# Performance work log

Hardware: AMD Instinct MI355X
Metric: run time of the kernel (lower is better)

The kernel has to match this reference:

```python
"""One inference step of a 1-layer hybrid decoder trunk with parallel head groups (Hymba-style).

Each layer: a single combined input projection whose columns are split between a Mamba-2 SSD
head group and a Gated DeltaNet head group; both read the same input. Each group has its own causal
depthwise conv, its own chunked causal scan and its own SiLU-gated RMSNorm. Outputs are concatenated
over head groups into ONE output projection, followed by the DeepNorm post-norm
x <- LayerNorm(ALPHA * x + out).

Inputs:
  x_prompt        (BATCH, SEQ, D_MODEL)        new sequences, positions 0..SEQ-1
  x_sample        (DEC_BATCH, DEC_SEQ, D_MODEL) new tokens at positions PAST_LEN..PAST_LEN+DEC_SEQ-1
  state_ssd       (DEPTH, DEC_BATCH, SSD_HEADS, SSD_HEAD_DIM, SSD_STATE)   SSD recurrent state
  state_ssd_conv  (DEPTH, DEC_BATCH, CONV_K-1, SSD_CONV_DIM)               last raw x/B/C rows
  state_gdn       (DEPTH, DEC_BATCH, GDN_HEADS, GDN_HEAD_DIM, GDN_HEAD_DIM) delta-rule state (k x v)
  state_gdn_conv  (DEPTH, DEC_BATCH, CONV_K-1, GDN_CONV_DIM)               last raw q/k/v rows
  weights (leading DEPTH axis).
Returns the tuple
  (y_prompt (BATCH,SEQ,D_MODEL), y_sample (DEC_BATCH,DEC_SEQ,D_MODEL),
   new_state_ssd_prompt (DEPTH,BATCH,SSD_HEADS,SSD_HEAD_DIM,SSD_STATE),
   new_state_ssd_conv_prompt (DEPTH,BATCH,CONV_K-1,SSD_CONV_DIM),
   new_state_gdn_prompt (DEPTH,BATCH,GDN_HEADS,GDN_HEAD_DIM,GDN_HEAD_DIM),
   new_state_gdn_conv_prompt (DEPTH,BATCH,CONV_K-1,GDN_CONV_DIM),
   new_state_ssd_sample, new_state_ssd_conv_sample, new_state_gdn_sample, new_state_gdn_conv_sample
   (same layouts with DEC_BATCH)).
"""
import math
import jax, jax.numpy as jnp
from jax import lax

D_MODEL = 4096
BATCH = 4
SEQ = 2048
DEPTH = 1
DEC_BATCH = 128
DEC_SEQ = 1

MIX_WIDTH = 2 * D_MODEL
SSD_WIDTH = MIX_WIDTH // 2
GDN_WIDTH = MIX_WIDTH - SSD_WIDTH
SSD_HEAD_DIM = 64
SSD_HEADS = SSD_WIDTH // SSD_HEAD_DIM
SSD_GROUPS = 8
SSD_HPG = SSD_HEADS // SSD_GROUPS
SSD_STATE = 128
SSD_CONV_DIM = SSD_WIDTH + 2 * SSD_GROUPS * SSD_STATE
GDN_HEAD_DIM = 128
GDN_HEADS = GDN_WIDTH // GDN_HEAD_DIM
GDN_QK_WIDTH = GDN_HEADS * GDN_HEAD_DIM
GDN_CONV_DIM = 2 * GDN_QK_WIDTH + GDN_WIDTH
CONV_K = 4
CHUNK = 64
D_IN_PROJ = SSD_WIDTH + SSD_CONV_DIM + SSD_HEADS + GDN_CONV_DIM + GDN_WIDTH + 2 * GDN_HEADS
ALPHA = (2 * DEPTH) ** 0.25
DEEPNORM_BETA = (8 * DEPTH) ** -0.25
NORM_EPS = 1e-6


def _split_points():
    sizes = [SSD_WIDTH, SSD_CONV_DIM, SSD_HEADS, GDN_CONV_DIM, GDN_WIDTH, GDN_HEADS, GDN_HEADS]
    pts, acc = [], 0
    for s in sizes[:-1]:
        acc += s
        pts.append(acc)
    return pts


def _causal_conv_silu(u, prev, w, b):
    L = u.shape[1]
    full = jnp.concatenate([prev.astype(u.dtype), u], axis=1)
    acc = full[:, 0:L] * w[0]
    for j in range(1, CONV_K):
        acc = acc + full[:, j:j + L] * w[j]
    if b is not None:
        acc = acc + b
    return jax.nn.silu(acc), full[:, L:]


def _to_chunks(a, q, nc):
    pad = nc * q - a.shape[1]
    a = jnp.pad(a, [(0, 0), (0, pad)] + [(0, 0)] * (a.ndim - 2))
    a = a.reshape((a.shape[0], nc, q) + a.shape[2:])
    return jnp.moveaxis(a, 1, 0)


def _from_chunks(ys, L):
    ys = jnp.moveaxis(ys, 0, 1)
    return ys.reshape((ys.shape[0], -1) + ys.shape[3:])[:, :L]


def _ssd_scan(xdt, dA, Bm, Cm, h0):
    L = xdt.shape[1]
    q = min(CHUNK, L)
    nc = -(-L // q)
    tri = jnp.tril(jnp.ones((q, q), bool))[None, :, :, None, None]

    def step(h, inp):
        xdt_c, dA_c, B_c, C_c = inp
        cum = jnp.cumsum(dA_c, axis=1)
        decay = jnp.exp(jnp.where(tri, cum[:, :, None] - cum[:, None, :], -jnp.inf))
        cb = jnp.einsum('btgn,bsgn->btsg', C_c, B_c)
        y = jnp.einsum('btsg,btsgh,bsghp->btghp', cb, decay, xdt_c)
        y = y + jnp.einsum('btgn,bghpn->btghp', C_c, h) * jnp.exp(cum)[..., None]
        last = cum[:, -1]
        w_s = jnp.exp(last[:, None] - cum)
        h = h * jnp.exp(last)[..., None, None] + jnp.einsum('bsgn,bsgh,bsghp->bghpn', B_c, w_s, xdt_c)
        return h, y

    hT, ys = lax.scan(step, h0, (_to_chunks(xdt, q, nc), _to_chunks(dA, q, nc),
                                 _to_chunks(Bm, q, nc), _to_chunks(Cm, q, nc)))
    return _from_chunks(ys, L), hT


def _gdn_scan(qh, kh, vh, g, beta, S0):
    L = qh.shape[1]
    q = min(CHUNK, L)
    nc = -(-L // q)
    tri = jnp.tril(jnp.ones((q, q), bool))
    tri_strict = jnp.tril(jnp.ones((q, q), bool), -1)
    eye = jnp.eye(q, dtype=jnp.float32)

    def step(S, inp):
        q_c, k_c, v_c, g_c, b_c = inp
        cum = jnp.cumsum(g_c, axis=1)
        cum_h = jnp.moveaxis(cum, 1, 2)
        b_h = jnp.moveaxis(b_c, 1, 2)
        decay = jnp.exp(jnp.where(tri, cum_h[..., :, None] - cum_h[..., None, :], -jnp.inf))
        kk = jnp.einsum('bthd,bshd->bhts', k_c, k_c)
        M = jnp.where(tri_strict, kk * decay * b_h[..., :, None], 0.0) + eye
        v_beta = jnp.einsum('bthd,bth->bhtd', v_c, b_c)
        k_beta = jnp.einsum('bthd,bth->bhtd', k_c, b_c * jnp.exp(cum))
        U = lax.linalg.triangular_solve(M, v_beta, left_side=True, lower=True)
        W = lax.linalg.triangular_solve(M, k_beta, left_side=True, lower=True)
        v_new = U - jnp.einsum('bhtk,bhkv->bhtv', W, S)
        qk = jnp.einsum('bthd,bshd->bhts', q_c, k_c) * decay
        o = (jnp.einsum('bthk,bhkv->bthv', q_c * jnp.exp(cum)[..., None], S)
             + jnp.einsum('bhts,bhsv->bthv', qk, v_new))
        last = cum_h[..., -1]
        S = (S * jnp.exp(last)[..., None, None]
             + jnp.einsum('bshk,bhs,bhsv->bhkv', k_c, jnp.exp(last[..., None] - cum_h), v_new))
        return S, o

    ST, os_ = lax.scan(step, S0, (_to_chunks(qh, q, nc), _to_chunks(kh, q, nc), _to_chunks(vh, q, nc),
                                  _to_chunks(g, q, nc), _to_chunks(beta, q, nc)))
    return _from_chunks(os_, L), ST


def _rms(x):
    return x * lax.rsqrt(jnp.mean(x * x, axis=-1, keepdims=True) + NORM_EPS)


def _l2norm(x):
    return x * lax.rsqrt(jnp.sum(x * x, axis=-1, keepdims=True) + NORM_EPS)


def _layernorm(x, g, b):
    xf = x.astype(jnp.float32)
    mu = jnp.mean(xf, axis=-1, keepdims=True)
    xc = xf - mu
    var = jnp.mean(xc * xc, axis=-1, keepdims=True)
    return (xc * lax.rsqrt(var + 1e-5) * g + b).astype(x.dtype)


def _layer(x, h_ssd, conv_ssd, s_gdn, conv_gdn, w_in, ssd_conv_w, ssd_conv_b, ssd_dt_bias, ssd_a_log,
           ssd_d, ssd_norm_w, gdn_conv_w, gdn_dt_bias, gdn_a_log, gdn_norm_w, w_out, ln_g, ln_b):
    f32 = jnp.float32
    Bsz, L, _ = x.shape
    proj = x @ w_in
    z_s, xbc, dt_raw, qkv, z_g, b_raw, a_raw = jnp.split(proj, _split_points(), axis=-1)

    xbc, conv_ssd_new = _causal_conv_silu(xbc, conv_ssd, ssd_conv_w, ssd_conv_b)
    xs, Bm, Cm = jnp.split(xbc.astype(f32), [SSD_WIDTH, SSD_WIDTH + SSD_GROUPS * SSD_STATE], axis=-1)
    xs = xs.reshape(Bsz, L, SSD_GROUPS, SSD_HPG, SSD_HEAD_DIM)
    Bm = Bm.reshape(Bsz, L, SSD_GROUPS, SSD_STATE)
    Cm = Cm.reshape(Bsz, L, SSD_GROUPS, SSD_STATE)
    dt = jax.nn.softplus(dt_raw.astype(f32) + ssd_dt_bias).reshape(Bsz, L, SSD_GROUPS, SSD_HPG)
    A = -jnp.exp(ssd_a_log.astype(f32)).reshape(SSD_GROUPS, SSD_HPG)
    h0 = h_ssd.astype(f32).reshape(Bsz, SSD_GROUPS, SSD_HPG, SSD_HEAD_DIM, SSD_STATE)
    y, h_new = _ssd_scan(xs * dt[..., None], dt * A, Bm, Cm, h0)
    y = y + xs * ssd_d.astype(f32).reshape(SSD_GROUPS, SSD_HPG)[..., None]
    u = y.reshape(Bsz, L, SSD_WIDTH) * jax.nn.silu(z_s.astype(f32))
    y_ssd = _rms(u.reshape(Bsz, L, SSD_GROUPS, -1)).reshape(Bsz, L, SSD_WIDTH) * ssd_norm_w

    qkv, conv_gdn_new = _causal_conv_silu(qkv, conv_gdn, gdn_conv_w, None)
    qg, kg, vg = jnp.split(qkv.astype(f32), [GDN_QK_WIDTH, 2 * GDN_QK_WIDTH], axis=-1)
    qg = _l2norm(qg.reshape(Bsz, L, GDN_HEADS, GDN_HEAD_DIM)) * (GDN_HEAD_DIM ** -0.5)
    kg = _l2norm(kg.reshape(Bsz, L, GDN_HEADS, GDN_HEAD_DIM))
    vg = vg.reshape(Bsz, L, GDN_HEADS, GDN_HEAD_DIM)
    beta = jax.nn.sigmoid(b_raw.astype(f32))
    g = -jnp.exp(gdn_a_log.astype(f32)) * jax.nn.softplus(a_raw.astype(f32) + gdn_dt_bias)
    o, s_new = _gdn_scan(qg, kg, vg, g, beta, s_gdn.astype(f32))
    zg = jax.nn.silu(z_g.astype(f32)).reshape(Bsz, L, GDN_HEADS, GDN_HEAD_DIM)
    y_gdn = (_rms(o) * gdn_norm_w * zg).reshape(Bsz, L, GDN_WIDTH)

    mix = jnp.concatenate([y_ssd, y_gdn], axis=-1).astype(x.dtype)
    out = mix @ w_out
    x_new = _layernorm(ALPHA * x + out, ln_g, ln_b)
    h_new = h_new.reshape(Bsz, SSD_HEADS, SSD_HEAD_DIM, SSD_STATE)
    return x_new, h_new, conv_ssd_new, s_new, conv_gdn_new


def setup_inputs(seed: int = 0) -> dict:
    key = jax.random.key(seed)
    ks = jax.random.split(key, 24)
    f32 = jnp.float32

    def nrm(k, shape, s):
        return s * jax.random.normal(k, shape, f32)

    def dt_bias(k, n):
        dt = jnp.exp(jax.random.uniform(k, (DEPTH, n), f32, math.log(1e-3), math.log(1e-1)))
        return dt + jnp.log(-jnp.expm1(-dt))

    def a_log(k, n):
        return jnp.log(jax.random.uniform(k, (DEPTH, n), f32, 1.0, 16.0))

    return {
        'x_prompt': nrm(ks[0], (BATCH, SEQ, D_MODEL), 1.0),
        'x_sample': nrm(ks[1], (DEC_BATCH, DEC_SEQ, D_MODEL), 1.0),
        'state_ssd': nrm(ks[2], (DEPTH, DEC_BATCH, SSD_HEADS, SSD_HEAD_DIM, SSD_STATE), 0.5),
        'state_ssd_conv': nrm(ks[3], (DEPTH, DEC_BATCH, CONV_K - 1, SSD_CONV_DIM), 1.0),
        'state_gdn': nrm(ks[4], (DEPTH, DEC_BATCH, GDN_HEADS, GDN_HEAD_DIM, GDN_HEAD_DIM), GDN_HEAD_DIM ** -0.5),
        'state_gdn_conv': nrm(ks[5], (DEPTH, DEC_BATCH, CONV_K - 1, GDN_CONV_DIM), 1.0),
        'w_in': nrm(ks[6], (DEPTH, D_MODEL, D_IN_PROJ), D_MODEL ** -0.5),
        'ssd_conv_w': nrm(ks[7], (DEPTH, CONV_K, SSD_CONV_DIM), CONV_K ** -0.5),
        'ssd_conv_b': nrm(ks[8], (DEPTH, SSD_CONV_DIM), 0.02),
        'ssd_dt_bias': dt_bias(ks[9], SSD_HEADS),
        'ssd_a_log': a_log(ks[10], SSD_HEADS),
        'ssd_d': 1.0 + nrm(ks[11], (DEPTH, SSD_HEADS), 0.1),
        'ssd_norm_w': 1.0 + nrm(ks[12], (DEPTH, SSD_WIDTH), 0.1),
        'gdn_conv_w': nrm(ks[13], (DEPTH, CONV_K, GDN_CONV_DIM), CONV_K ** -0.5),
        'gdn_dt_bias': dt_bias(ks[14], GDN_HEADS),
        'gdn_a_log': a_log(ks[15], GDN_HEADS),
        'gdn_norm_w': 1.0 + nrm(ks[16], (DEPTH, GDN_HEAD_DIM), 0.1),
        'w_out': nrm(ks[17], (DEPTH, MIX_WIDTH, D_MODEL), DEEPNORM_BETA * MIX_WIDTH ** -0.5),
        'ln_g': 1.0 + nrm(ks[18], (DEPTH, D_MODEL), 0.1),
        'ln_b': nrm(ks[19], (DEPTH, D_MODEL), 0.02),
    }


def reference(x_prompt, x_sample, state_ssd, state_ssd_conv, state_gdn, state_gdn_conv, w_in, ssd_conv_w,
              ssd_conv_b, ssd_dt_bias, ssd_a_log, ssd_d, ssd_norm_w, gdn_conv_w, gdn_dt_bias, gdn_a_log,
              gdn_norm_w, w_out, ln_g, ln_b):
    bp = x_prompt.shape[0]
    hp, hs = x_prompt, x_sample
    p_ssd, p_ssd_conv, p_gdn, p_gdn_conv = [], [], [], []
    s_ssd, s_ssd_conv, s_gdn, s_gdn_conv = [], [], [], []
    for l in range(DEPTH):
        wl = (w_in[l], ssd_conv_w[l], ssd_conv_b[l], ssd_dt_bias[l], ssd_a_log[l], ssd_d[l], ssd_norm_w[l],
              gdn_conv_w[l], gdn_dt_bias[l], gdn_a_log[l], gdn_norm_w[l], w_out[l], ln_g[l], ln_b[l])
        hp, a1, a2, a3, a4 = _layer(
            hp,
            jnp.zeros((bp, SSD_HEADS, SSD_HEAD_DIM, SSD_STATE), jnp.float32),
            jnp.zeros((bp, CONV_K - 1, SSD_CONV_DIM), x_prompt.dtype),
            jnp.zeros((bp, GDN_HEADS, GDN_HEAD_DIM, GDN_HEAD_DIM), jnp.float32),
            jnp.zeros((bp, CONV_K - 1, GDN_CONV_DIM), x_prompt.dtype),
            *wl)
        p_ssd.append(a1); p_ssd_conv.append(a2); p_gdn.append(a3); p_gdn_conv.append(a4)
        hs, b1, b2, b3, b4 = _layer(hs, state_ssd[l], state_ssd_conv[l], state_gdn[l], state_gdn_conv[l], *wl)
        s_ssd.append(b1); s_ssd_conv.append(b2); s_gdn.append(b3); s_gdn_conv.append(b4)
    return (hp, hs,
            jnp.stack(p_ssd), jnp.stack(p_ssd_conv), jnp.stack(p_gdn), jnp.stack(p_gdn_conv),
            jnp.stack(s_ssd), jnp.stack(s_ssd_conv), jnp.stack(s_gdn), jnp.stack(s_gdn_conv))
```

## Files before the change

### kernel.hip

```cpp
#include <hip/hip_runtime.h>
#include <cstdio>
#include <cstdint>

#ifndef PROBE_REP
#define PROBE_REP 0
#endif
#ifndef MK_FUSED
#define MK_FUSED 1
#endif

#define LAS __attribute__((address_space(3)))
typedef unsigned short bf16_t;
typedef short bf16x8 __attribute__((ext_vector_type(8)));
typedef float f32x4 __attribute__((ext_vector_type(4)));
typedef float f32x2v __attribute__((ext_vector_type(2)));
typedef unsigned u32x4 __attribute__((ext_vector_type(4)));
typedef unsigned u32x2 __attribute__((ext_vector_type(2)));

constexpr int DM = 4096, NTP = 8192, NTS = 128, NTOK = 8320, MPAD = 8448;
constexpr int NPROJ = 26752, P_LD = 26624, NPAD = 26880, MIXW = 8192, G_LD = 256;
constexpr int C_ZS = 0, C_XBC = 4096, C_QKV = 10240, C_ZG = 22528;
constexpr float ALPHA = 1.189207115002721f;
constexpr int LDS_BYTES = 163840;
constexpr int LDS_MISC = LDS_BYTES - 64;

constexpr size_t OFF_BAR = 0;
constexpr size_t OFF_XB  = 16384;
constexpr size_t OFF_WB  = OFF_XB  + (size_t)MPAD * DM * 2;
constexpr size_t OFF_WOB = OFF_WB  + (size_t)NPAD * DM * 2;
constexpr size_t OFF_P   = OFF_WOB + (size_t)DM * MIXW * 2;
constexpr size_t OFF_G32 = OFF_P   + (size_t)MPAD * P_LD * 2;
constexpr size_t OFF_MIX = OFF_G32 + (size_t)MPAD * G_LD * 4;
constexpr size_t OFF_U32 = OFF_MIX + (size_t)MPAD * MIXW * 2;
constexpr size_t OFF_R   = OFF_U32 + (size_t)MPAD * DM * 4;
constexpr size_t OFF_RPART = OFF_R + (size_t)MPAD * DM * 4;
constexpr size_t WS_END  = OFF_RPART + (size_t)16 * NTS * DM * 4;
constexpr int QCTR_WORD = 3584;

constexpr size_t O_YP = 0;
constexpr size_t O_YS = O_YP + (size_t)NTP * DM;
constexpr size_t O_SSD_P = O_YS + (size_t)NTS * DM;
constexpr size_t O_SSDC_P = O_SSD_P + (size_t)4 * 64 * 64 * 128;
constexpr size_t O_GDN_P = O_SSDC_P + (size_t)4 * 3 * 6144;
constexpr size_t O_GDNC_P = O_GDN_P + (size_t)4 * 32 * 128 * 128;
constexpr size_t O_SSD_S = O_GDNC_P + (size_t)4 * 3 * 12288;
constexpr size_t O_SSDC_S = O_SSD_S + (size_t)128 * 64 * 64 * 128;
constexpr size_t O_GDN_S = O_SSDC_S + (size_t)128 * 3 * 6144;
constexpr size_t O_GDNC_S = O_GDN_S + (size_t)128 * 32 * 128 * 128;

struct Params {
    const float* x_prompt; const float* x_sample; const float* state_ssd; const float* state_ssd_conv; const float* state_gdn; const float* state_gdn_conv;
    const float* w_in; const float* ssd_conv_w; const float* ssd_conv_b; const float* ssd_dt_bias; const float* ssd_a_log; const float* ssd_d; const float* ssd_norm_w;
    const float* gdn_conv_w; const float* gdn_dt_bias; const float* gdn_a_log; const float* gdn_norm_w; const float* w_out; const float* ln_g; const float* ln_b;
    float* out; unsigned char* ws;
};

__device__ __forceinline__ unsigned cvt_pk_bf16(float lo, float hi) { unsigned r; asm volatile("v_cvt_pk_bf16_f32 %0, %1, %2" : "=v"(r) : "v"(lo), "v"(hi)); return r; }
__device__ __forceinline__ float bf2f(bf16_t v) { return __uint_as_float(((unsigned)v) << 16); }
__device__ __forceinline__ bf16_t f2bf(float f) { unsigned u = __float_as_uint(f); u += 0x7FFFu + ((u >> 16) & 1u); return (bf16_t)(u >> 16); }
__device__ __forceinline__ float silu_f(float x) { return x / (1.f + __expf(-x)); }
__device__ __forceinline__ float sigmoid_f(float x) { return 1.f / (1.f + __expf(-x)); }
__device__ __forceinline__ float softplus_f(float x) { return x > 20.f ? x : log1pf(expf(x)); }
__device__ __forceinline__ f32x4 ldbf4(const bf16_t* p) { const u32x2 v = *(const u32x2*)p; f32x4 r; r[0] = __uint_as_float(v[0] << 16); r[1] = __uint_as_float(v[0] & 0xffff0000u); r[2] = __uint_as_float(v[1] << 16); r[3] = __uint_as_float(v[1] & 0xffff0000u); return r; }
__device__ __forceinline__ int opaque_tid() { int t = threadIdx.x; asm volatile("" : "+v"(t)); return t; }
__device__ __forceinline__ size_t tiled_off(int row, int col, int K) {
    const int r = row & 127, c = col & 63, st = (r >> 4) * 2 + (c >> 5), ob = (r & 15) * 64 + (c & 31) * 2;
    return ((size_t)(row >> 7) * (K >> 6) + (col >> 6)) * 8192 + ((st * 1024 + (ob ^ (((ob >> 9) & 1) << 5))) >> 1);
}
__device__ __forceinline__ float wave_sum(float v) {
#pragma unroll
    for (int m = 32; m >= 1; m >>= 1) v += __shfl_xor(v, m);
    return v;
}

#define XB_TMO      128
#define XB_XCNT(j)  (256  + 64 * (j))
#define XB_XSUB(j)  (1280 + 64 * (j))
#define XB_XGEN(j)  (2304 + 64 * (j))
#define XB_TOP      3328
#define XB_TOPGEN   3392
#define XCD_BAR_WORDS 3456
#define XB_SPIN_CAP (1u << 18)
__device__ __forceinline__ unsigned xb_ld(unsigned* p)              { return __hip_atomic_load(p, __ATOMIC_RELAXED, __HIP_MEMORY_SCOPE_AGENT); }
__device__ __forceinline__ unsigned xb_add(unsigned* p, unsigned v) { return __hip_atomic_fetch_add(p, v, __ATOMIC_RELAXED, __HIP_MEMORY_SCOPE_AGENT); }
__device__ __forceinline__ unsigned xb_xcc_id() { return (unsigned)__builtin_amdgcn_s_getreg((3 << 11) | 20) & 0xFu; }
#define XB_SPIN(cond, bar) do { unsigned _sp = 0; while (cond) { __builtin_amdgcn_s_sleep(1); \
    if ((++_sp & 255u) == 0u) { if (xb_ld(&(bar)[XB_TMO])) break; if (_sp > XB_SPIN_CAP) { atomicAdd(&(bar)[XB_TMO], 1u); break; } } } } while (0)
struct XcdBarrier { unsigned* bar; unsigned x; volatile LAS unsigned* st; };
__device__ __forceinline__ XcdBarrier xcd_barrier_post(unsigned* bar, volatile LAS unsigned* st) {
    XcdBarrier b; b.bar = bar; b.x = xb_xcc_id(); b.st = st;
    if (threadIdx.x == 0) (void)xb_add(&bar[XB_XCNT(b.x)], 1u);
    return b;
}
__device__ __forceinline__ void xcd_barrier_complete(unsigned* bar, unsigned x, unsigned& nloc, unsigned& nx) {
    const unsigned G = gridDim.x * gridDim.y * gridDim.z;
    unsigned sum, cnt, mine, sp = 0u;
    for (;;) {
        sum = 0u; cnt = 0u; mine = 0u;
#pragma unroll
        for (unsigned j = 0; j < 16; ++j) { const unsigned c = xb_ld(&bar[XB_XCNT(j)]); sum += c; cnt += (c > 0u) ? 1u : 0u; mine = (j == x) ? c : mine; }
        if (sum == G) break;
        __builtin_amdgcn_s_sleep(1);
        if ((++sp & 255u) == 0u) { if (xb_ld(&bar[XB_TMO])) break; if (sp > XB_SPIN_CAP) { atomicAdd(&bar[XB_TMO], 1u); break; } }
    }
    nloc = mine > 0u ? mine : 1u; nx = cnt > 0u ? cnt : 1u;
}
__device__ __forceinline__ void xcd_barrier(const XcdBarrier& b) {
    asm volatile("s_waitcnt vmcnt(0)" ::: "memory");
    __syncthreads();
    if (threadIdx.x == 0) {
        unsigned* bar = b.bar;
        __builtin_amdgcn_s_waitcnt(0);
        unsigned nloc = b.st[0], nx = b.st[1];
        if (nloc == 0u) { xcd_barrier_complete(bar, b.x, nloc, nx); b.st[0] = nloc; b.st[1] = nx; }
        const unsigned old = xb_add(&bar[XB_XSUB(b.x)], 1u);
        const unsigned gen = old / nloc;
        if (old + 1u == (gen + 1u) * nloc) {
            __builtin_amdgcn_fence(__ATOMIC_RELEASE, "agent");
            asm volatile("s_waitcnt vmcnt(0)" ::: "memory");
            const unsigned og = xb_add(&bar[XB_TOP], 1u);
            const unsigned tg = og / nx;
            if (og + 1u == (tg + 1u) * nx) xb_add(&bar[XB_TOPGEN], 1u);
            else XB_SPIN(xb_ld(&bar[XB_TOPGEN]) == tg, bar);
            __builtin_amdgcn_fence(__ATOMIC_ACQUIRE, "agent");
            xb_add(&bar[XB_XGEN(b.x)], 1u);
            asm volatile("s_waitcnt vmcnt(0)" ::: "memory");
        } else {
            XB_SPIN(xb_ld(&bar[XB_XGEN(b.x)]) == gen, bar);
            __builtin_amdgcn_fence(__ATOMIC_ACQUIRE, "agent");
            asm volatile("s_waitcnt vmcnt(0)" ::: "memory");
        }
    }
    __syncthreads();
}

namespace pg8 {
constexpr int BM = 256, BK = 64, HALF = 128, HTB = HALF * BK * 2, STAGE_BYTES = 8 * HTB, NXCD = 8, WGM = 8;
__host__ __device__ __forceinline__ int lds_byte(int r, int c) { const int st = (r >> 4) * 2 + (c >> 5), rr = r & 15, cc = c & 31, ob = rr * 64 + cc * 2; return st * 1024 + (ob ^ (((ob >> 9) & 1) << 5)); }
__host__ __device__ __forceinline__ void stage_rc(int b, int& R, int& C) { const int st = b / 1024, sb = b % 1024, swz = sb ^ (((sb >> 9) & 1) << 5); R = (st >> 1) * 16 + swz / 64; C = (st & 1) * 32 + (swz % 64) / 2; }
__host__ __device__ __forceinline__ int perm32(int rho) { const int n = rho >> 4, i = rho & 15; return 8 * (i >> 2) + 4 * n + (i & 3); }
struct Unit { int pm, pn; };
struct Gemm { const bf16_t* A; const bf16_t* Bt; int M, N, K; };
struct StaticOrder {
    int nM, nN, nwg, G, c; bool swapmn;
    __host__ __device__ void init(int M, int N, int G_, int c_, bool sw = false) { swapmn = sw; nM = (sw ? N : M) / BM; nN = (sw ? M : N) / BM; nwg = nM * nN; G = G_; c = c_; }
    __host__ __device__ bool next(int i, Unit& u) const {
        const long L = (long)i * G + c; if (L >= nwg) return false;
        int wgid = (int)L; { const int q = nwg / NXCD, r = nwg % NXCD, xcd = wgid % NXCD, off = wgid / NXCD; wgid = (xcd < r ? xcd * (q + 1) : r * (q + 1) + (xcd - r) * q) + off; }
        const int nig = WGM * nN, gid = wgid / nig, fm = gid * WGM, gsz = (nM - fm) < WGM ? (nM - fm) : WGM;
        const int a = fm + ((wgid % nig) % gsz), b = (wgid % nig) / gsz;
        u.pm = swapmn ? b : a; u.pn = swapmn ? a : b; return true;
    }
    __device__ __forceinline__ void a_ready(const Unit&) const {}
    __device__ __forceinline__ void done(const Unit&) const {}
};

struct EpiProj {
    static constexpr bool PERM = true, AFTER_DRAIN = false;
    bf16_t* P; float* G;
    __device__ __forceinline__ void operator()(const f32x4 (&acc)[2][2][4][2], const Unit& u, int wr, int wc, int fr, int fq) const {
        const int row0 = u.pm * BM + wr * 64 + fr;
        if (u.pn < 104) {
            const int col0 = u.pn * BM + wc * 32 + 8 * fq;
#pragma unroll
            for (int ai = 0; ai < 2; ++ai)
#pragma unroll
                for (int m = 0; m < 4; ++m) { bf16_t* rowp = P + (size_t)(row0 + ai * HALF + m * 16) * P_LD + col0;
#pragma unroll
                    for (int bj = 0; bj < 2; ++bj) { const f32x4 v0 = acc[ai][bj][m][0], v1 = acc[ai][bj][m][1];
                        u32x4 w; w[0] = cvt_pk_bf16(v0[0], v0[1]); w[1] = cvt_pk_bf16(v0[2], v0[3]); w[2] = cvt_pk_bf16(v1[0], v1[1]); w[3] = cvt_pk_bf16(v1[2], v1[3]);
                        *(u32x4*)(rowp + bj * HALF) = w; } }
        } else {
#pragma unroll
            for (int ai = 0; ai < 2; ++ai)
#pragma unroll
                for (int m = 0; m < 4; ++m) { float* rowp = G + (size_t)(row0 + ai * HALF + m * 16) * G_LD + wc * 32 + 8 * fq;
                    *(f32x4*)(rowp) = acc[ai][0][m][0]; *(f32x4*)(rowp + 4) = acc[ai][0][m][1]; }
        }
    }
};
struct EpiOut {
    static constexpr bool PERM = false, AFTER_DRAIN = false;
    float* R; const float* xp; const float* xs;
    __device__ __forceinline__ void operator()(const f32x4 (&acc)[2][2][4][2], const Unit& u, int wr, int wc, int fr, int fq) const {
        const int row0 = u.pm * BM + wr * 64 + fr, col0 = u.pn * BM + wc * 32 + 4 * fq;
#pragma unroll
        for (int ai = 0; ai < 2; ++ai)
#pragma unroll
            for (int m = 0; m < 4; ++m) { const int r = row0 + ai * HALF + m * 16;
                { const float* xr = xp + (size_t)r * DM; float* rr = R + (size_t)r * DM;
#pragma unroll
                    for (int bj = 0; bj < 2; ++bj)
#pragma unroll
                        for (int n = 0; n < 2; ++n) { const int c = col0 + bj * HALF + n * 16; const f32x4 xv = *(const f32x4*)(xr + c); *(f32x4*)(rr + c) = acc[ai][bj][m][n] + ALPHA * xv; } } }
    }
};

template <class Epi, class Sched, bool ALIGN_EPI = false, bool SP2 = false>
__device__ __forceinline__ void gemm_phase(LAS unsigned char* lds, const Gemm g, const Sched& S, const Epi& E) {
    const int tid = threadIdx.x, wid = __builtin_amdgcn_readfirstlane(tid >> 6), lane = tid & 63, wr = wid >> 2, wc = wid & 3, fr = lane & 15, fq = lane >> 4;
    const int K = g.K, nt = K / BK;
    unsigned voffA[2], voffB[2];
#pragma unroll
    for (int i = 0; i < 2; ++i) { voffA[i] = (unsigned)(tid * 16 + i * 8192); voffB[i] = voffA[i]; }
    const size_t kstep = (size_t)(HTB);
    const size_t hstep = (size_t)HALF * K * 2;
    const size_t tstep = 2 * hstep;
    const unsigned ldsw = (unsigned)wid * 1024u;
    const int aoff = lds_byte(wr * 64 + fr, fq * 8), boff = lds_byte(wc * 32 + fr, fq * 8);
#define PG8_SA(b, h) (((b) * 2 + (h)) * HTB)
#define PG8_SB(b, h) ((4 + (b) * 2 + (h)) * HTB)
#define PG8_STAGE(bufoff, gbase, voff) do { _Pragma("unroll") for (int _i = 0; _i < 2; ++_i) \
        __builtin_amdgcn_global_load_lds((const unsigned*)((const char*)(gbase) + (voff)[_i]), (LAS unsigned*)(lds + (bufoff) + ldsw + _i * 8192), 16, 0, 0); } while (0)
#define PG8_LDA(dst, b, h) do { _Pragma("unroll") for (int m = 0; m < 4; ++m) _Pragma("unroll") for (int k = 0; k < 2; ++k) dst[m][k] = *(const LAS bf16x8*)(lds + PG8_SA(b, h) + aoff + m * 2048 + k * 1024); } while (0)
#define PG8_LDB(dst, b, h) do { _Pragma("unroll") for (int n = 0; n < 2; ++n) _Pragma("unroll") for (int k = 0; k < 2; ++k) dst[n][k] = *(const LAS bf16x8*)(lds + PG8_SB(b, h) + boff + n * 2048 + k * 1024); } while (0)
#define PG8_MMA(ai, bj, At, Bt) do { __builtin_amdgcn_s_setprio(1); _Pragma("unroll") for (int m = 0; m < 4; ++m) _Pragma("unroll") for (int n = 0; n < 2; ++n) _Pragma("unroll") for (int k = 0; k < 2; ++k) \
        acc[ai][bj][m][n] = __builtin_amdgcn_mfma_f32_16x16x32_bf16(Bt[n][k], At[m][k], acc[ai][bj][m][n], 0, 0, 0); __builtin_amdgcn_s_setprio(0); } while (0)
#define PG8_WAIT_V(n) asm volatile("s_waitcnt vmcnt(" #n ")" ::: "memory")
#define PG8_WAIT_L(n) asm volatile("s_waitcnt lgkmcnt(" #n ")" ::: "memory")
#define PG8_BAR __builtin_amdgcn_s_barrier()
#define PG8_SCHED __builtin_amdgcn_sched_barrier(0)
    Unit cur, nxt; int ui = 0;
    if (!S.next(0, cur)) return;
    f32x4 acc[2][2][4][2];
#pragma unroll
    for (int a = 0; a < 2; ++a)
#pragma unroll
        for (int b = 0; b < 2; ++b)
#pragma unroll
            for (int m = 0; m < 4; ++m)
#pragma unroll
                for (int n = 0; n < 2; ++n) acc[a][b][m][n] = (f32x4){0.f, 0.f, 0.f, 0.f};
    bf16x8 At[4][2], B0[2][2], B1[2][2];
    const char* cA = (const char*)g.A + (size_t)cur.pm * tstep; const char* cB = (const char*)g.Bt + (size_t)cur.pn * tstep;
    S.a_ready(cur);
    if constexpr (SP2) {
        PG8_STAGE(PG8_SB(0, 0), cB, voffB); PG8_STAGE(PG8_SB(0, 1), cB + hstep, voffB); PG8_STAGE(PG8_SA(0, 0), cA, voffA); PG8_STAGE(PG8_SA(0, 1), cA + hstep, voffA);
        if (wr == 1) PG8_BAR;
        PG8_WAIT_V(2); PG8_BAR;
        PG8_STAGE(PG8_SB(1, 0), cB + kstep, voffB); PG8_STAGE(PG8_SA(1, 0), cA + kstep, voffA); PG8_STAGE(PG8_SB(1, 1), cB + hstep + kstep, voffB);
        PG8_WAIT_V(6); PG8_BAR;
    } else {
        PG8_STAGE(PG8_SB(0, 0), cB, voffB); PG8_STAGE(PG8_SA(0, 0), cA, voffA); PG8_STAGE(PG8_SB(0, 1), cB + hstep, voffB); PG8_STAGE(PG8_SA(0, 1), cA + hstep, voffA);
        if (wr == 1) PG8_BAR;
        PG8_WAIT_V(4); PG8_BAR;
        PG8_STAGE(PG8_SB(1, 0), cB + kstep, voffB); PG8_STAGE(PG8_SA(1, 0), cA + kstep, voffA); PG8_STAGE(PG8_SB(1, 1), cB + hstep + kstep, voffB);
        PG8_WAIT_V(6); PG8_BAR;
    }
    for (;;) {
        const bool has_next = S.next(ui + 1, nxt);
        const char* nA = has_next ? (const char*)g.A + (size_t)nxt.pm * tstep : cA; const char* nB = has_next ? (const char*)g.Bt + (size_t)nxt.pn * tstep : cB;
        for (int t = 0; t < nt; t += 2) {
            const bool last = (t == nt - 2);
            const char* a1 = cA + (size_t)(t + 1) * kstep;
            const char* a2 = last ? nA : cA + (size_t)(t + 2) * kstep; const char* b2 = last ? nB : cB + (size_t)(t + 2) * kstep;
            const char* a3 = a2 + kstep; const char* b3 = b2 + kstep;
            if (last && has_next) S.a_ready(nxt);
            if constexpr (SP2) {
            PG8_LDB(B0, 0, 0); PG8_LDB(B1, 0, 1); PG8_SCHED; PG8_LDA(At, 0, 0); PG8_STAGE(PG8_SA(1, 1), a1 + hstep, voffA);
            PG8_WAIT_V(8); PG8_WAIT_L(0); PG8_BAR; PG8_MMA(0, 0, At, B0); PG8_MMA(0, 1, At, B1); PG8_BAR; PG8_SCHED;
            PG8_LDA(At, 0, 1); PG8_STAGE(PG8_SB(0, 0), b2, voffB); PG8_STAGE(PG8_SB(0, 1), b2 + hstep, voffB); PG8_STAGE(PG8_SA(0, 0), a2, voffA);
            PG8_WAIT_V(8); PG8_WAIT_L(0); PG8_BAR; PG8_MMA(1, 0, At, B0); PG8_MMA(1, 1, At, B1); PG8_BAR; PG8_SCHED;
            PG8_LDB(B0, 1, 0); PG8_LDB(B1, 1, 1); PG8_SCHED; PG8_LDA(At, 1, 0); PG8_STAGE(PG8_SA(0, 1), a2 + hstep, voffA);
            PG8_WAIT_V(8); PG8_WAIT_L(0); PG8_BAR; PG8_MMA(0, 0, At, B0); PG8_MMA(0, 1, At, B1); PG8_BAR; PG8_SCHED;
            PG8_LDA(At, 1, 1); PG8_STAGE(PG8_SB(1, 0), b3, voffB); PG8_STAGE(PG8_SB(1, 1), b3 + hstep, voffB); PG8_STAGE(PG8_SA(1, 0), a3, voffA);
            PG8_WAIT_V(8); PG8_WAIT_L(0); PG8_BAR; PG8_MMA(1, 0, At, B0); PG8_MMA(1, 1, At, B1); PG8_BAR; PG8_SCHED;
            } else {
            PG8_LDB(B0, 0, 0); PG8_SCHED; PG8_LDA(At, 0, 0); PG8_STAGE(PG8_SA(1, 1), a1 + hstep, voffA);
            PG8_WAIT_L(8); PG8_BAR; PG8_WAIT_L(0); PG8_MMA(0, 0, At, B0); PG8_BAR; PG8_SCHED;
            PG8_LDB(B1, 0, 1); PG8_STAGE(PG8_SB(0, 0), b2, voffB);
            PG8_BAR; PG8_WAIT_L(0); PG8_MMA(0, 1, At, B1); PG8_BAR;
            PG8_LDA(At, 0, 1); PG8_STAGE(PG8_SA(0, 0), a2, voffA);
            PG8_BAR; PG8_WAIT_L(0); PG8_MMA(1, 0, At, B0); PG8_BAR; PG8_SCHED;
            PG8_STAGE(PG8_SB(0, 1), b2 + hstep, voffB);
            PG8_WAIT_V(6); PG8_BAR; PG8_MMA(1, 1, At, B1); PG8_BAR;
            PG8_LDB(B0, 1, 0); PG8_SCHED; PG8_LDA(At, 1, 0); PG8_STAGE(PG8_SA(0, 1), a2 + hstep, voffA);
            PG8_WAIT_L(8); PG8_BAR; PG8_WAIT_L(0); PG8_MMA(0, 0, At, B0); PG8_BAR; PG8_SCHED;
            PG8_LDB(B1, 1, 1); PG8_STAGE(PG8_SB(1, 0), b3, voffB);
            PG8_BAR; PG8_WAIT_L(0); PG8_MMA(0, 1, At, B1); PG8_BAR;
            PG8_LDA(At, 1, 1); PG8_STAGE(PG8_SA(1, 0), a3, voffA);
            PG8_BAR; PG8_WAIT_L(0); PG8_MMA(1, 0, At, B0); PG8_BAR; PG8_SCHED;
            PG8_STAGE(PG8_SB(1, 1), b3 + hstep, voffB);
            PG8_WAIT_V(6); PG8_BAR; PG8_MMA(1, 1, At, B1); PG8_BAR;
            }
        }
        if constexpr (ALIGN_EPI) { if (wr == 0) PG8_BAR; }
        if constexpr (!Epi::AFTER_DRAIN) { E(acc, cur, wr, wc, fr, fq); S.done(cur); }
        if (!has_next) break;
#pragma unroll
        for (int a = 0; a < 2; ++a)
#pragma unroll
            for (int b = 0; b < 2; ++b)
#pragma unroll
                for (int m = 0; m < 4; ++m)
#pragma unroll
                    for (int n = 0; n < 2; ++n) acc[a][b][m][n] = (f32x4){0.f, 0.f, 0.f, 0.f};
        cur = nxt; cA = nA; cB = nB; ++ui;
        if constexpr (ALIGN_EPI) { if (wr == 1) PG8_BAR; }
    }
    PG8_WAIT_V(0);
    if constexpr (!ALIGN_EPI) { if (wr == 0) PG8_BAR; }
    PG8_BAR;
#undef PG8_SA
#undef PG8_SB
#undef PG8_STAGE
#undef PG8_LDA
#undef PG8_LDB
#undef PG8_MMA
#undef PG8_WAIT_V
#undef PG8_WAIT_L
#undef PG8_BAR
#undef PG8_SCHED
}
}

template <bool REMAP, bool PERM>
__device__ __forceinline__ void tconv(const float* __restrict__ src, int ldsrc, bf16_t* __restrict__ dst, int K, int ntn, LAS unsigned char* lds) {
    LAS unsigned* T = (LAS unsigned*)lds;
    const int tid = threadIdx.x, nkt = K / 128, total = nkt * ntn;
    for (int tile = blockIdx.x; tile < total; tile += gridDim.x) {
        const int nt = tile / nkt, kt = tile - nt * nkt, n0 = nt * 64, k0 = kt * 128;
        int on0 = n0; bool zero = false;
        if (REMAP) { if (n0 < 10240) on0 = n0; else if (n0 < 26624) on0 = n0 + 64; else if (n0 < 26688) on0 = n0 - 26624 + 10240; else if (n0 < 26752) on0 = n0; else zero = true; }
#pragma unroll
        for (int i = 0; i < 2; ++i) {
            const int rp = (tid >> 4) + 32 * i, c4 = tid & 15;
            f32x4 v0 = (f32x4){0.f, 0.f, 0.f, 0.f}, v1 = v0;
            if (!zero) { const float* s = src + (size_t)(k0 + 2 * rp) * ldsrc + on0 + c4 * 4; v0 = *(const f32x4*)s; v1 = *(const f32x4*)(s + ldsrc); }
#pragma unroll
            for (int j = 0; j < 4; ++j) T[(c4 * 4 + j) * 65 + rp] = cvt_pk_bf16(v0[j], v1[j]);
        }
        __syncthreads();
#pragma unroll
        for (int i = 0; i < 2; ++i) {
            const int n = (tid >> 4) + 32 * i, kc = tid & 15;
            u32x4 v; v[0] = T[n * 65 + kc * 4]; v[1] = T[n * 65 + kc * 4 + 1]; v[2] = T[n * 65 + kc * 4 + 2]; v[3] = T[n * 65 + kc * 4 + 3];
            int nn = n0 + n;
            if (PERM) { const int x = nn & 31; nn = (nn & ~31) + 16 * ((x >> 2) & 1) + 4 * (x >> 3) + (x & 3); }
            *(u32x4*)(dst + tiled_off(nn, k0 + kc * 8, K)) = v;
        }
        __syncthreads();
    }
}
__device__ __forceinline__ void phase_convert(const Params& p, LAS unsigned char* lds) {
    bf16_t* Xb = (bf16_t*)(p.ws + OFF_XB);
    const size_t n8 = (size_t)MPAD * DM / 8;
    for (size_t i = (size_t)blockIdx.x * 512 + threadIdx.x; i < n8; i += (size_t)gridDim.x * 512) {
        const size_t e = i * 8; const int row = (int)(e / DM);
        f32x4 a = (f32x4){0.f, 0.f, 0.f, 0.f}, b = a;
        if (row < NTP) { a = *(const f32x4*)(p.x_prompt + e); b = *(const f32x4*)(p.x_prompt + e + 4); }
        else if (row < NTOK) { const size_t e2 = e - (size_t)NTP * DM; a = *(const f32x4*)(p.x_sample + e2); b = *(const f32x4*)(p.x_sample + e2 + 4); }
        u32x4 o; o[0] = cvt_pk_bf16(a[0], a[1]); o[1] = cvt_pk_bf16(a[2], a[3]); o[2] = cvt_pk_bf16(b[0], b[1]); o[3] = cvt_pk_bf16(b[2], b[3]);
        *(u32x4*)(Xb + tiled_off(row, (int)(e - (size_t)row * DM), DM)) = o;
    }
    { u32x4* mz = (u32x4*)((bf16_t*)(p.ws + OFF_MIX) + (size_t)NTOK * MIXW); const size_t nz = (size_t)(MPAD - NTOK) * MIXW / 8;
      for (size_t i = (size_t)blockIdx.x * 512 + threadIdx.x; i < nz; i += (size_t)gridDim.x * 512) mz[i] = (u32x4){0u, 0u, 0u, 0u}; }
    tconv<true, true>(p.w_in, NPROJ, (bf16_t*)(p.ws + OFF_WB), DM, NPAD / 64, lds);
    tconv<false, false>(p.w_out, DM, (bf16_t*)(p.ws + OFF_WOB), MIXW, DM / 64, lds);
}

constexpr int N_GDN_P = 128, N_SSD_P = 128, N_GDN_S = 4096, N_SSD_S = 8192, N_ITEMS = N_GDN_P + N_SSD_P + N_GDN_S + N_SSD_S;
constexpr int GA_LD = 388, GO_LD = 132, SA_LD = 324, SY_LD = 68;

template <bool SAMPLE>
__device__ __forceinline__ void gdn_item(const Params& p, LAS unsigned char* lds, const int b, const int h) {
    LAS float* act = (LAS float*)lds;
    LAS float* tok = (LAS float*)(lds + 64 * GA_LD * 4);
    LAS float* obuf = (LAS float*)(lds + 64 * GA_LD * 4 + 1024);
    const bf16_t* P = (const bf16_t*)(p.ws + OFF_P); const float* G = (const float*)(p.ws + OFF_G32); bf16_t* MIX = (bf16_t*)(p.ws + OFF_MIX);
    const int tid = opaque_tid(), w = tid >> 6, lane = tid & 63, dgrp = lane >> 4, ecol = w * 16 + (lane & 15);
    float s[32];
    if (SAMPLE) { const float* S0 = p.state_gdn + (size_t)(b * 32 + h) * 16384;
#pragma unroll
        for (int i = 0; i < 32; ++i) s[i] = S0[(dgrp * 32 + i) * 128 + ecol]; }
    else {
#pragma unroll
        for (int i = 0; i < 32; ++i) s[i] = 0.f; }
    const int T = SAMPLE ? 1 : 64, NC = SAMPLE ? 1 : 32;
    const size_t rowbase = SAMPLE ? (size_t)(NTP + b) : (size_t)b * 2048;
    const float Aneg = -expf(p.gdn_a_log[h]), dtb = p.gdn_dt_bias[h];
    float* convout = p.out + (SAMPLE ? O_GDNC_S : O_GDNC_P);
    for (int c = 0; c < NC; ++c) {
        const int t0 = c * 64;
        for (int idx = tid; idx < T * 96; idx += 512) {
            const int t = idx / 96, cq = idx - t * 96, col = cq * 4, ch = (col >> 7) * 4096 + h * 128 + (col & 127);
            f32x4 a = (f32x4){0.f, 0.f, 0.f, 0.f};
#pragma unroll
            for (int j = 0; j < 4; ++j) {
                const f32x4 wv = *(const f32x4*)(p.gdn_conv_w + j * 12288 + ch);
                f32x4 rv = (f32x4){0.f, 0.f, 0.f, 0.f};
                if (SAMPLE) { if (j < 3) rv = *(const f32x4*)(p.state_gdn_conv + ((size_t)b * 3 + j) * 12288 + ch); else rv = ldbf4(P + rowbase * P_LD + C_QKV + ch);
                    if (j >= 1) *(f32x4*)(convout + ((size_t)b * 3 + (j - 1)) * 12288 + ch) = rv; }
                else { const int tt = t0 + t - 3 + j; if (tt >= 0) rv = ldbf4(P + (rowbase + tt) * P_LD + C_QKV + ch);
                    if (j == 3 && c == 31 && t >= 61) *(f32x4*)(convout + ((size_t)b * 3 + (t - 61)) * 12288 + ch) = rv; }
                a += wv * rv;
            }
            f32x4 o; o[0] = silu_f(a[0]); o[1] = silu_f(a[1]); o[2] = silu_f(a[2]); o[3] = silu_f(a[3]);
            *(LAS f32x4*)(act + t * GA_LD + col) = o;
        }
        __syncthreads();
#pragma unroll 1
        for (int r = 0; r < 8; ++r) { const int t = w * 8 + r; if (t < T) {
            LAS float* ar = act + t * GA_LD;
            const float q0 = ar[lane], q1 = ar[64 + lane], k0 = ar[128 + lane], k1 = ar[192 + lane];
            const float sq = wave_sum(q0 * q0 + q1 * q1), sk = wave_sum(k0 * k0 + k1 * k1);
            const float rq = rsqrtf(sq + 1e-6f) * 0.08838834764831845f, rk = rsqrtf(sk + 1e-6f);
            ar[lane] = q0 * rq; ar[64 + lane] = q1 * rq; ar[128 + lane] = k0 * rk; ar[192 + lane] = k1 * rk; } }
        if (tid < T) { const size_t row = rowbase + t0 + tid; const float araw = G[row * G_LD + 96 + h], braw = G[row * G_LD + 64 + h];
            tok[tid * 2] = sigmoid_f(braw); tok[tid * 2 + 1] = expf(Aneg * softplus_f(araw + dtb)); }
        __syncthreads();
#pragma unroll 1
        for (int t = 0; t < T; ++t) {
            LAS float* ar = act + t * GA_LD;
            const float beta = tok[t * 2], eg = tok[t * 2 + 1];
            float kk[32], qq[32];
#pragma unroll
            for (int i = 0; i < 8; ++i) { const f32x4 kv = *(LAS f32x4*)(ar + 128 + dgrp * 32 + i * 4); kk[4 * i] = kv[0]; kk[4 * i + 1] = kv[1]; kk[4 * i + 2] = kv[2]; kk[4 * i + 3] = kv[3]; }
            float ks = 0.f;
#pragma unroll
            for (int i = 0; i < 32; ++i) ks += kk[i] * s[i];
            ks += __shfl_xor(ks, 16); ks += __shfl_xor(ks, 32);
            const float vnew = beta * (ar[256 + ecol] - eg * ks);
#pragma unroll
            for (int i = 0; i < 8; ++i) { const f32x4 qv = *(LAS f32x4*)(ar + dgrp * 32 + i * 4); qq[4 * i] = qv[0]; qq[4 * i + 1] = qv[1]; qq[4 * i + 2] = qv[2]; qq[4 * i + 3] = qv[3]; }
            float o = 0.f;
#pragma unroll
            for (int i = 0; i < 32; ++i) { s[i] = eg * s[i] + kk[i] * vnew; o += qq[i] * s[i]; }
            o += __shfl_xor(o, 16); o += __shfl_xor(o, 32);
            if (dgrp == 0) obuf[t * GO_LD + ecol] = o;
        }
        __syncthreads();
#pragma unroll 1
        for (int r = 0; r < 8; ++r) { const int t = w * 8 + r; if (t < T) {
            const float o0 = obuf[t * GO_LD + lane], o1 = obuf[t * GO_LD + 64 + lane];
            const float rs = rsqrtf(wave_sum(o0 * o0 + o1 * o1) * (1.f / 128.f) + 1e-6f);
            const size_t row = rowbase + t0 + t;
            const float z0 = bf2f(P[row * P_LD + C_ZG + h * 128 + lane]), z1 = bf2f(P[row * P_LD + C_ZG + h * 128 + 64 + lane]);
            MIX[tiled_off((int)row, 4096 + h * 128 + lane, MIXW)] = f2bf(o0 * rs * p.gdn_norm_w[lane] * silu_f(z0));
            MIX[tiled_off((int)row, 4096 + h * 128 + 64 + lane, MIXW)] = f2bf(o1 * rs * p.gdn_norm_w[64 + lane] * silu_f(z1)); } }
        __syncthreads();
    }
    float* So = p.out + (SAMPLE ? O_GDN_S : O_GDN_P) + (size_t)(b * 32 + h) * 16384;
#pragma unroll
    for (int i = 0; i < 32; ++i) So[(dgrp * 32 + i) * 128 + ecol] = s[i];
}

template <bool SAMPLE>
__device__ __forceinline__ void ssd_item(const Params& p, LAS unsigned char* lds, const int b, const int h) {
    LAS float* act = (LAS float*)lds;
    LAS float* tok = (LAS float*)(lds + 64 * SA_LD * 4);
    LAS float* ybuf = (LAS float*)(lds + 64 * SA_LD * 4 + 1024);
    const bf16_t* P = (const bf16_t*)(p.ws + OFF_P); const float* G = (const float*)(p.ws + OFF_G32); float* U = (float*)(p.ws + OFF_U32);
    const int tid = opaque_tid(), w = tid >> 6, lane = tid & 63, pp = w * 8 + (lane >> 3), nch = lane & 7, g = h >> 3;
    float hs[16];
    if (SAMPLE) { const float* H0 = p.state_ssd + ((size_t)(b * 64 + h) * 64 + pp) * 128;
#pragma unroll
        for (int i = 0; i < 4; ++i) { const f32x4 v = *(const f32x4*)(H0 + i * 32 + nch * 4); hs[4 * i] = v[0]; hs[4 * i + 1] = v[1]; hs[4 * i + 2] = v[2]; hs[4 * i + 3] = v[3]; } }
    else {
#pragma unroll
        for (int i = 0; i < 16; ++i) hs[i] = 0.f; }
    const int T = SAMPLE ? 1 : 64, NC = SAMPLE ? 1 : 32;
    const size_t rowbase = SAMPLE ? (size_t)(NTP + b) : (size_t)b * 2048;
    const float Aneg = -expf(p.ssd_a_log[h]), dtb = p.ssd_dt_bias[h], Dh = p.ssd_d[h];
    float* convout = p.out + (SAMPLE ? O_SSDC_S : O_SSDC_P);
    for (int c = 0; c < NC; ++c) {
        const int t0 = c * 64;
        for (int idx = tid; idx < T * 80; idx += 512) {
            const int t = idx / 80, cq = idx - t * 80, col = cq * 4;
            const int ch = col < 64 ? h * 64 + col : (col < 192 ? 4096 + g * 128 + (col - 64) : 5120 + g * 128 + (col - 192));
            const bool wr_state = (col < 64) || ((h & 7) == 0);
            f32x4 a = *(const f32x4*)(p.ssd_conv_b + ch);
#pragma unroll
            for (int j = 0; j < 4; ++j) {
                const f32x4 wv = *(const f32x4*)(p.ssd_conv_w + j * 6144 + ch);
                f32x4 rv = (f32x4){0.f, 0.f, 0.f, 0.f};
                if (SAMPLE) { if (j < 3) rv = *(const f32x4*)(p.state_ssd_conv + ((size_t)b * 3 + j) * 6144 + ch); else rv = ldbf4(P + rowbase * P_LD + C_XBC + ch);
                    if (j >= 1 && wr_state) *(f32x4*)(convout + ((size_t)b * 3 + (j - 1)) * 6144 + ch) = rv; }
                else { const int tt = t0 + t - 3 + j; if (tt >= 0) rv = ldbf4(P + (rowbase + tt) * P_LD + C_XBC + ch);
                    if (j == 3 && c == 31 && t >= 61 && wr_state) *(f32x4*)(convout + ((size_t)b * 3 + (t - 61)) * 6144 + ch) = rv; }
                a += wv * rv;
            }
            f32x4 o; o[0] = silu_f(a[0]); o[1] = silu_f(a[1]); o[2] = silu_f(a[2]); o[3] = silu_f(a[3]);
            *(LAS f32x4*)(act + t * SA_LD + col) = o;
        }
        if (tid < T) { const size_t row = rowbase + t0 + tid; const float dt = softplus_f(G[row * G_LD + h] + dtb);
            tok[tid * 2] = dt; tok[tid * 2 + 1] = expf(dt * Aneg); }
        __syncthreads();
#pragma unroll 1
        for (int t = 0; t < T; ++t) {
            LAS float* ar = act + t * SA_LD;
            const float dt = tok[t * 2], eA = tok[t * 2 + 1];
            const float xdt = ar[pp] * dt;
            float y = 0.f;
#pragma unroll
            for (int i = 0; i < 4; ++i) { const f32x4 bv = *(LAS f32x4*)(ar + 64 + i * 32 + nch * 4), cv = *(LAS f32x4*)(ar + 192 + i * 32 + nch * 4);
#pragma unroll
                for (int j = 0; j < 4; ++j) { hs[4 * i + j] = eA * hs[4 * i + j] + xdt * bv[j]; y += cv[j] * hs[4 * i + j]; } }
            y += __shfl_xor(y, 1); y += __shfl_xor(y, 2); y += __shfl_xor(y, 4);
            if (nch == 0) ybuf[t * SY_LD + pp] = y;
        }
        __syncthreads();
        for (int idx = tid; idx < T * 64; idx += 512) { const int t = idx >> 6, q = idx & 63; const size_t row = rowbase + t0 + t;
            const float z = bf2f(P[row * P_LD + C_ZS + h * 64 + q]);
            U[row * DM + h * 64 + q] = (ybuf[t * SY_LD + q] + act[t * SA_LD + q] * Dh) * silu_f(z); }
        __syncthreads();
    }
    float* Ho = p.out + (SAMPLE ? O_SSD_S : O_SSD_P) + ((size_t)(b * 64 + h) * 64 + pp) * 128;
#pragma unroll
    for (int i = 0; i < 4; ++i) { f32x4 v; v[0] = hs[4 * i]; v[1] = hs[4 * i + 1]; v[2] = hs[4 * i + 2]; v[3] = hs[4 * i + 3]; *(f32x4*)(Ho + i * 32 + nch * 4) = v; }
}

typedef __bf16 bf16x2_t __attribute__((ext_vector_type(2)));
typedef short bf16x4 __attribute__((ext_vector_type(4)));
__device__ __forceinline__ unsigned pk_bf16(float lo, float hi) { const f32x2v v = {lo, hi}; return __builtin_bit_cast(unsigned, __builtin_convertvector(v, bf16x2_t)); }
__device__ __forceinline__ bf16x8 pack2(const f32x4 lo, const f32x4 hi) { u32x4 r; r[0] = pk_bf16(lo[0], lo[1]); r[1] = pk_bf16(lo[2], lo[3]); r[2] = pk_bf16(hi[0], hi[1]); r[3] = pk_bf16(hi[2], hi[3]); return __builtin_bit_cast(bf16x8, r); }
__device__ __forceinline__ bf16x8 ld_perm(const LAS bf16_t* rowp, int q) { const u32x2 a = *(const LAS u32x2*)(rowp + 4 * q), b = *(const LAS u32x2*)(rowp + 16 + 4 * q); u32x4 r; r[0] = a[0]; r[1] = a[1]; r[2] = b[0]; r[3] = b[1]; return __builtin_bit_cast(bf16x8, r); }
__device__ __forceinline__ bf16x8 ld_nat(const LAS bf16_t* rowp, int q) { return *(const LAS bf16x8*)(rowp + 8 * q); }
#define MFMA16(a, b, c) __builtin_amdgcn_mfma_f32_16x16x32_bf16((a), (b), (c), 0, 0, 0)

#define BAR_LDS() do { asm volatile("s_waitcnt lgkmcnt(0)" ::: "memory"); __builtin_amdgcn_s_barrier(); asm volatile("" ::: "memory"); } while (0)
#define WAIT_VM0() asm volatile("s_waitcnt vmcnt(0)" ::: "memory")
#define LDP(base, off) __builtin_bit_cast(bf16x8, (u32x4){(*(const LAS u32x2*)((base) + (off)))[0], (*(const LAS u32x2*)((base) + (off)))[1], (*(const LAS u32x2*)((base) + (off) + 16))[0], (*(const LAS u32x2*)((base) + (off) + 16))[1]})
__device__ __forceinline__ float blo(unsigned v) { return __uint_as_float(v << 16); }
__device__ __forceinline__ float bhi(unsigned v) { return __uint_as_float(v & 0xffff0000u); }
__device__ __forceinline__ void dma_raw(LAS unsigned char* lds_raw, const bf16_t* P, const bf16_t* zsrc, const size_t rowbase, const int t0, const int c0, const int c1, const int c2, const int w, const int lane) {
#pragma unroll
    for (int kk = 0; kk < 7; ++kk) {
        int k = w + 8 * kk; k = k > 50 ? 50 : k;
        int seg = 4 * k + (lane >> 4); seg = seg > 200 ? 200 : seg;
        const int row = seg / 3, sec = seg - row * 3, tt = t0 - 3 + row;
        const bf16_t* src = tt >= 0 ? P + (rowbase + tt) * P_LD + (sec == 0 ? c0 : (sec == 1 ? c1 : c2)) : zsrc;
        __builtin_amdgcn_global_load_lds((const unsigned*)(src + (lane & 15) * 8), (LAS unsigned*)(lds_raw + k * 1024), 16, 0, 0);
    }
}
__device__ __forceinline__ float reduce16(float (&v)[16], const int lane) {
#pragma unroll
    for (int i = 0; i < 8; ++i) { const bool up = (lane & 32) != 0; const float send = up ? v[i] : v[i + 8], keep = up ? v[i + 8] : v[i]; v[i] = keep + __shfl_xor(send, 32); }
#pragma unroll
    for (int i = 0; i < 4; ++i) { const bool up = (lane & 16) != 0; const float send = up ? v[i] : v[i + 4], keep = up ? v[i + 4] : v[i]; v[i] = keep + __shfl_xor(send, 16); }
#pragma unroll
    for (int i = 0; i < 2; ++i) { const bool up = (lane & 8) != 0; const float send = up ? v[i] : v[i + 2], keep = up ? v[i + 2] : v[i]; v[i] = keep + __shfl_xor(send, 8); }
    { const bool up = (lane & 4) != 0; const float send = up ? v[0] : v[1], keep = up ? v[1] : v[0]; v[0] = keep + __shfl_xor(send, 4); }
    v[0] += __shfl_xor(v[0], 2); v[0] += __shfl_xor(v[0], 1);
    return v[0];
}

constexpr int GL_RAW = 0, GL_QA = 52224, GL_KA = 69632, GL_OB = GL_KA  , GL_KAT = 87040, GL_WL = 105472, GL_AB = 122880, GL_QK = 132096,
              GL_ADT = 141312, GL_TF = 145408, GL_TOK = 147456, GL_SSQ = 148480, GL_LAST = 148992, GL_WTS = 149056;
__device__ __forceinline__ void gdn_chunk_item(const Params& p, LAS unsigned char* lds, const int b, const int h) {
    const bf16_t* P = (const bf16_t*)(p.ws + OFF_P); const float* G = (const float*)(p.ws + OFF_G32); bf16_t* MIX = (bf16_t*)(p.ws + OFF_MIX);
    const bf16_t* zsrc = (const bf16_t*)(p.ws + OFF_XB) + (size_t)NTOK * DM;
    const size_t rowbase = (size_t)b * 2048;
    const float Aneg = -expf(p.gdn_a_log[h]), dtb = p.gdn_dt_bias[h];
    const int c0 = C_QKV + h * 128, c1 = C_QKV + 4096 + h * 128, c2 = C_QKV + 8192 + h * 128;
    f32x4 Sacc[8];
#pragma unroll
    for (int j = 0; j < 8; ++j) Sacc[j] = (f32x4){0.f, 0.f, 0.f, 0.f};
    float g_araw = 0.f, g_braw = 0.f;
    {
        const int tid = opaque_tid(), lane = tid & 63, w = __builtin_amdgcn_readfirstlane(tid >> 6);
        for (int i = tid; i < (9216 * 2) / 4; i += 512) ((LAS unsigned*)(lds + GL_AB))[i] = 0u;
        for (int i = tid; i < 1536; i += 512) { const int j = i / 384, cc = i - j * 384; ((LAS float*)(lds + GL_WTS))[i] = p.gdn_conv_w[j * 12288 + (cc >> 7) * 4096 + h * 128 + (cc & 127)]; }
        dma_raw(lds + GL_RAW, P, zsrc, rowbase, 0, c0, c1, c2, w, lane);
        if (w == 0) { g_araw = G[(rowbase + lane) * G_LD + 96 + h]; g_braw = G[(rowbase + lane) * G_LD + 64 + h]; }
    }
#pragma unroll 1
    for (int c = 0; c < 32; ++c) {
        const int t0 = c * 64;
        WAIT_VM0(); BAR_LDS();
        {
            const int tid = opaque_tid(), lane = tid & 63, w = tid >> 6;
            const LAS unsigned char* rawl = lds + GL_RAW + (8 * w) * 768 + lane * 4; const LAS float* wts = (const LAS float*)(lds + GL_WTS) + 2 * lane;
            float ssv[16];
#pragma unroll
            for (int sec = 0; sec < 2; ++sec) {
                f32x2v wj[4];
#pragma unroll
                for (int j = 0; j < 4; ++j) wj[j] = *(const LAS f32x2v*)(wts + j * 384 + sec * 128);
                float x0[11], x1[11];
#pragma unroll
                for (int rr = 0; rr < 11; ++rr) { const unsigned u = *(const LAS unsigned*)(rawl + rr * 768 + sec * 256); x0[rr] = blo(u); x1[rr] = bhi(u); }
                unsigned pk[8];
#pragma unroll
                for (int t = 0; t < 8; ++t) {
                    const float a0 = silu_f(wj[0][0] * x0[t] + wj[1][0] * x0[t + 1] + wj[2][0] * x0[t + 2] + wj[3][0] * x0[t + 3]);
                    const float a1 = silu_f(wj[0][1] * x1[t] + wj[1][1] * x1[t + 1] + wj[2][1] * x1[t + 2] + wj[3][1] * x1[t + 3]);
                    ssv[2 * t + sec] = a0 * a0 + a1 * a1; pk[t] = pk_bf16(a0, a1);
                    *(LAS unsigned*)(lds + (sec == 0 ? GL_QA : GL_KA) + ((8 * w + t) * 136 + 2 * lane) * 2) = pk[t];
                }
                if (sec == 1) {
                    u32x4 ke, ko;
#pragma unroll
                    for (int t2 = 0; t2 < 4; ++t2) { ke[t2] = (pk[2 * t2] & 0xffffu) | (pk[2 * t2 + 1] << 16); ko[t2] = (pk[2 * t2] >> 16) | (pk[2 * t2 + 1] & 0xffff0000u); }
                    *(LAS u32x4*)(lds + GL_KAT + ((2 * lane) * 72 + 8 * w) * 2) = ke; *(LAS u32x4*)(lds + GL_KAT + ((2 * lane + 1) * 72 + 8 * w) * 2) = ko;
                }
            }
            const float tot = reduce16(ssv, lane);
            if ((lane & 3) == 0) ((LAS float*)(lds + GL_SSQ))[16 * w + (lane >> 2)] = tot;
            if (c == 31 && w == 7) {
                float* convout = p.out + O_GDNC_P + (size_t)b * 3 * 12288 + h * 128 + 2 * lane;
#pragma unroll
                for (int j = 0; j < 3; ++j)
#pragma unroll
                    for (int sec = 0; sec < 3; ++sec) { const unsigned u = *(const LAS unsigned*)(lds + GL_RAW + ((64 + j) * 3 + sec) * 256 + lane * 4); *(f32x2v*)(convout + j * 12288 + sec * 4096) = (f32x2v){blo(u), bhi(u)}; }
            }
        }
        BAR_LDS();
        {
            const int tid = opaque_tid(), lane = tid & 63;
            if ((tid >> 6) == 0) {
                const LAS float* ssq = (const LAS float*)(lds + GL_SSQ);
                float cs = Aneg * softplus_f(g_araw + dtb); const float beta = sigmoid_f(g_braw);
                if (c < 31) { const size_t row = rowbase + t0 + 64 + lane; g_araw = G[row * G_LD + 96 + h]; g_braw = G[row * G_LD + 64 + h]; }
#pragma unroll
                for (int d = 1; d < 64; d <<= 1) { const float n = __shfl_up(cs, d); if (lane >= d) cs += n; }
                f32x4 tv; tv[0] = rsqrtf(ssq[lane * 2] + 1e-6f) * 0.08838834764831845f; tv[1] = rsqrtf(ssq[lane * 2 + 1] + 1e-6f); tv[2] = beta; tv[3] = cs;
                ((LAS f32x4*)(lds + GL_TOK))[lane] = tv; if (lane == 63) *(LAS float*)(lds + GL_LAST) = cs;
            }
        }
        BAR_LDS();
        {
            const int tid = opaque_tid(), w = tid >> 6, lane = tid & 63, r = lane & 15, q = lane >> 4;
#pragma unroll 1
            for (int job = w; job < 20; job += 8) {
                const int tj = job < 10 ? job : job - 10; const bool isQK = job >= 10;
                const int ti = tj >= 6 ? 3 : (tj >= 3 ? 2 : (tj >= 1 ? 1 : 0)), si = tj - (ti * (ti + 1)) / 2;
                const LAS bf16_t* Ab = (const LAS bf16_t*)(lds + (isQK ? GL_QA : GL_KA)) + (ti * 16 + r) * 136 + 8 * q; const LAS bf16_t* Bb = (const LAS bf16_t*)(lds + GL_KA) + (si * 16 + r) * 136 + 8 * q;
                f32x4 acc = (f32x4){0.f, 0.f, 0.f, 0.f};
#pragma unroll
                for (int kk = 0; kk < 4; ++kk) acc = MFMA16(*(const LAS bf16x8*)(Ab + kk * 32), *(const LAS bf16x8*)(Bb + kk * 32), acc);
                const int s = si * 16 + r; const f32x4 ts = ((const LAS f32x4*)(lds + GL_TOK))[s];
                const LAS f32x4* tq = (const LAS f32x4*)(lds + GL_TOK) + ti * 16 + 4 * q;
                float val[4];
#pragma unroll
                for (int reg = 0; reg < 4; ++reg) { const int t = ti * 16 + 4 * q + reg; const f32x4 tt = tq[reg]; const float dec = __expf(tt[3] - ts[3]);
                    val[reg] = isQK ? (s <= t ? acc[reg] * tt[0] * ts[1] * dec : 0.f) : (s < t ? -(acc[reg] * tt[1] * ts[1] * tt[2] * dec) : 0.f); }
                LAS bf16_t* dst = (LAS bf16_t*)(lds + (isQK ? GL_QK : GL_AB)) + (ti * 16 + 4 * q) * 72 + s;
                const bool diagKK = (!isQK) && (ti == si);
#pragma unroll
                for (int reg = 0; reg < 4; ++reg) dst[reg * 72] = diagKK ? (bf16_t)0 : (bf16_t)(pk_bf16(val[reg], 0.f) & 0xffffu);
                if (diagKK) *(LAS f32x4*)((LAS float*)(lds + GL_ADT) + (ti * 16 + r) * 16 + 4 * q) = (f32x4){val[0], val[1], val[2], val[3]};
            }
        }
        BAR_LDS();
        {
            const int tid = opaque_tid(), w = tid >> 6, lane = tid & 63, r = lane & 15, q = lane >> 4;
            if (w < 4) {
                const LAS float* A = (const LAS float*)(lds + GL_ADT) + w * 256;
                float tr[16];
#pragma unroll
                for (int j = 15; j >= 0; --j) { float v = (j == r) ? 1.f : 0.f;
#pragma unroll
                    for (int k = j + 1; k < 16; ++k) v += tr[k] * A[j * 16 + k];
                    tr[j] = v; }
                const float s0 = q == 0 ? tr[0] : (q == 1 ? tr[4] : (q == 2 ? tr[8] : tr[12])), s1 = q == 0 ? tr[1] : (q == 1 ? tr[5] : (q == 2 ? tr[9] : tr[13]));
                const float s2 = q == 0 ? tr[2] : (q == 1 ? tr[6] : (q == 2 ? tr[10] : tr[14])), s3 = q == 0 ? tr[3] : (q == 1 ? tr[7] : (q == 2 ? tr[11] : tr[15]));
                u32x2 tv; tv[0] = pk_bf16(s0, s1); tv[1] = pk_bf16(s2, s3); ((LAS u32x2*)(lds + GL_TF))[w * 64 + lane] = tv;
            }
        }
        BAR_LDS();
        f32x4 U[4];
        {
            const int tid = opaque_tid(), w = tid >> 6, lane = tid & 63, r = lane & 15, q = lane >> 4, E = w * 16 + r;
            const LAS f32x4* tq = (const LAS f32x4*)(lds + GL_TOK) + 4 * q;
            const LAS bf16_t* RvE = (const LAS bf16_t*)(lds + GL_RAW) + ((4 * q) * 3 + 2) * 128 + E; const LAS bf16_t* KaE = (const LAS bf16_t*)(lds + GL_KA) + (4 * q) * 136 + E;
            const LAS bf16_t* AbR = (const LAS bf16_t*)(lds + GL_AB) + r * 72 + 4 * q;
            const LAS u32x2* TfL = (const LAS u32x2*)(lds + GL_TF) + lane;
            LAS bf16_t* WlE = (LAS bf16_t*)(lds + GL_WL) + (4 * q) * 136 + E;
            const LAS float* wv = (const LAS float*)(lds + GL_WTS) + 256 + E;
            const float w0 = wv[0], w1 = wv[384], w2 = wv[768], w3 = wv[1152];
            u32x4 XU[2], XW[2];
            XU[0] = XU[1] = XW[0] = XW[1] = (u32x4){0u, 0u, 0u, 0u};
#pragma unroll
            for (int i = 0; i < 4; ++i) {
                f32x4 au, aw; float xr[7];
#pragma unroll
                for (int k = 0; k < 7; ++k) xr[k] = bf2f(RvE[(16 * i + k) * 384]);
#pragma unroll
                for (int reg = 0; reg < 4; ++reg) { const f32x4 tt = tq[16 * i + reg];
                    au[reg] = silu_f(w0 * xr[reg] + w1 * xr[reg + 1] + w2 * xr[reg + 2] + w3 * xr[reg + 3]) * tt[2]; aw[reg] = bf2f(KaE[(16 * i + reg) * 136]) * (tt[1] * tt[2] * __expf(tt[3])); }
                if (i >= 1) { const bf16x8 a = LDP(AbR, 16 * i * 72); au = MFMA16(a, __builtin_bit_cast(bf16x8, XU[0]), au); aw = MFMA16(a, __builtin_bit_cast(bf16x8, XW[0]), aw); }
                if (i == 3) { const bf16x8 a = LDP(AbR, 48 * 72 + 32); au = MFMA16(a, __builtin_bit_cast(bf16x8, XU[1]), au); aw = MFMA16(a, __builtin_bit_cast(bf16x8, XW[1]), aw); }
                const u32x2 tf = TfL[i * 64]; const u32x4 ta = (u32x4){tf[0], tf[1], 0u, 0u};
                const u32x4 yu = (u32x4){pk_bf16(au[0], au[1]), pk_bf16(au[2], au[3]), 0u, 0u}, yw = (u32x4){pk_bf16(aw[0], aw[1]), pk_bf16(aw[2], aw[3]), 0u, 0u};
                const f32x4 z4 = (f32x4){0.f, 0.f, 0.f, 0.f};
                const f32x4 xu = MFMA16(__builtin_bit_cast(bf16x8, ta), __builtin_bit_cast(bf16x8, yu), z4), xw = MFMA16(__builtin_bit_cast(bf16x8, ta), __builtin_bit_cast(bf16x8, yw), z4);
                U[i] = xu;
                XU[i >> 1][2 * (i & 1)] = pk_bf16(xu[0], xu[1]); XU[i >> 1][2 * (i & 1) + 1] = pk_bf16(xu[2], xu[3]);
                XW[i >> 1][2 * (i & 1)] = pk_bf16(xw[0], xw[1]); XW[i >> 1][2 * (i & 1) + 1] = pk_bf16(xw[2], xw[3]);
#pragma unroll
                for (int reg = 0; reg < 4; ++reg) WlE[(16 * i + reg) * 136] = (bf16_t)(pk_bf16(-xw[reg], 0.f) & 0xffffu);
            }
        }
        BAR_LDS();
        u32x4 zreg[2];
        {
            const int tid = opaque_tid(), lane = tid & 63, w = __builtin_amdgcn_readfirstlane(tid >> 6);
#pragma unroll
            for (int it = 0; it < 2; ++it) { const int idx = tid + it * 512; zreg[it] = *(const u32x4*)(P + (rowbase + t0 + (idx >> 4)) * P_LD + C_ZG + h * 128 + (idx & 15) * 8); }
            if (c < 31) dma_raw(lds + GL_RAW, P, zsrc, rowbase, t0 + 64, c0, c1, c2, w, lane);
        }
        {
            const int tid = opaque_tid(), w = tid >> 6, lane = tid & 63, r = lane & 15, q = lane >> 4, E = w * 16 + r;
            const LAS f32x4* tq = (const LAS f32x4*)(lds + GL_TOK) + 4 * q;
            const LAS bf16_t* WlR = (const LAS bf16_t*)(lds + GL_WL) + r * 136 + 4 * q; const LAS bf16_t* QaR = (const LAS bf16_t*)(lds + GL_QA) + r * 136 + 4 * q;
            const LAS bf16_t* QkR = (const LAS bf16_t*)(lds + GL_QK) + r * 72 + 4 * q; const LAS bf16_t* KtR = (const LAS bf16_t*)(lds + GL_KAT) + r * 72 + 4 * q;
            LAS bf16_t* obE = (LAS bf16_t*)(lds + GL_OB) + (4 * q) * 136 + E;
            bf16x8 Sb[4];
#pragma unroll
            for (int kp = 0; kp < 4; ++kp) Sb[kp] = pack2(Sacc[2 * kp], Sacc[2 * kp + 1]);
            const float last = *(const LAS float*)(lds + GL_LAST);
            f32x4 vn[4], oo[4], vs[4];
#pragma unroll
            for (int i = 0; i < 4; ++i) { f32x4 acc = U[i];
#pragma unroll
                for (int kp = 0; kp < 4; ++kp) acc = MFMA16(LDP(WlR, 16 * i * 136 + 32 * kp), Sb[kp], acc);
                vn[i] = acc; }
#pragma unroll
            for (int i = 0; i < 4; ++i) { f32x4 acc = (f32x4){0.f, 0.f, 0.f, 0.f};
#pragma unroll
                for (int kp = 0; kp < 4; ++kp) acc = MFMA16(LDP(QaR, 16 * i * 136 + 32 * kp), Sb[kp], acc);
#pragma unroll
                for (int reg = 0; reg < 4; ++reg) { const f32x4 tt = tq[16 * i + reg]; acc[reg] *= tt[0] * __expf(tt[3]); vs[i][reg] = vn[i][reg] * (tt[1] * __expf(last - tt[3])); }
                oo[i] = acc; }
            bf16x8 Vn[2], Vs[2];
            Vn[0] = pack2(vn[0], vn[1]); Vn[1] = pack2(vn[2], vn[3]); Vs[0] = pack2(vs[0], vs[1]); Vs[1] = pack2(vs[2], vs[3]);
#pragma unroll
            for (int i = 0; i < 4; ++i) {
                oo[i] = MFMA16(LDP(QkR, 16 * i * 72), Vn[0], oo[i]);
                if (i >= 2) oo[i] = MFMA16(LDP(QkR, 16 * i * 72 + 32), Vn[1], oo[i]);
            }
            const float el = __expf(last);
#pragma unroll
            for (int j = 0; j < 8; ++j) { f32x4 acc = Sacc[j] * el;
                acc = MFMA16(LDP(KtR, 16 * j * 72), Vs[0], acc); acc = MFMA16(LDP(KtR, 16 * j * 72 + 32), Vs[1], acc);
                Sacc[j] = acc; }
#pragma unroll
            for (int i = 0; i < 4; ++i)
#pragma unroll
                for (int reg = 0; reg < 4; ++reg) obE[(16 * i + reg) * 136] = (bf16_t)(pk_bf16(oo[i][reg], 0.f) & 0xffffu);
        }
        BAR_LDS();
        {
            const int tid = opaque_tid();
#pragma unroll
            for (int it = 0; it < 2; ++it) { const int idx = tid + it * 512, t = idx >> 4, e8 = (idx & 15) * 8;
                const u32x4 ov = *(const LAS u32x4*)(lds + GL_OB + (t * 136 + e8) * 2);
                float o[8];
#pragma unroll
                for (int k = 0; k < 4; ++k) { o[2 * k] = blo(ov[k]); o[2 * k + 1] = bhi(ov[k]); }
                float ss = 0.f;
#pragma unroll
                for (int k = 0; k < 8; ++k) ss += o[k] * o[k];
                ss += __shfl_xor(ss, 1); ss += __shfl_xor(ss, 2); ss += __shfl_xor(ss, 4); ss += __shfl_xor(ss, 8);
                const float rs = rsqrtf(ss * (1.f / 128.f) + 1e-6f);
                const f32x4 n0 = *(const f32x4*)(p.gdn_norm_w + e8), n1 = *(const f32x4*)(p.gdn_norm_w + e8 + 4);
                u32x4 res;
#pragma unroll
                for (int k = 0; k < 4; ++k) { const float za = blo(zreg[it][k]), zb = bhi(zreg[it][k]); const float na = k < 2 ? n0[2 * k] : n1[2 * k - 4], nb = k < 2 ? n0[2 * k + 1] : n1[2 * k - 3];
                    res[k] = pk_bf16(o[2 * k] * rs * na * silu_f(za), o[2 * k + 1] * rs * nb * silu_f(zb)); }
                *(u32x4*)(MIX + tiled_off((int)(rowbase + t0 + t), 4096 + h * 128 + e8, MIXW)) = res; }
        }
    }
    {
        const int tid = opaque_tid(), w = tid >> 6, lane = tid & 63, r = lane & 15, q = lane >> 4, E = w * 16 + r;
        float* So = p.out + O_GDN_P + (size_t)(b * 32 + h) * 16384 + (4 * q) * 128 + E;
#pragma unroll
        for (int j = 0; j < 8; ++j)
#pragma unroll
            for (int reg = 0; reg < 4; ++reg) So[(16 * j + reg) * 128] = Sacc[j][reg];
    }
}

constexpr int SL_RAW = 0, SL_CA = 52224, SL_BA = 69632, SL_BAT = 87040, SL_XST = 105472, SL_CB = 123904, SL_TOK = 133120, SL_LAST = 135168, SL_YB = 135232, SL_WTS = 152640, SL_BIAS = 158784;
__device__ __forceinline__ void ssd_chunk_item(const Params& p, LAS unsigned char* lds, const int b, const int g, const int hp) {
    const bf16_t* P = (const bf16_t*)(p.ws + OFF_P); const float* G = (const float*)(p.ws + OFF_G32); float* Uo = (float*)(p.ws + OFF_U32);
    const bf16_t* zsrc = (const bf16_t*)(p.ws + OFF_XB) + (size_t)NTOK * DM;
    const int h0 = g * 8 + hp * 2;
    const size_t rowbase = (size_t)b * 2048;
    const int c0 = C_XBC + h0 * 64, c1 = C_XBC + 4096 + g * 128, c2 = C_XBC + 5120 + g * 128;
    f32x4 Hacc[8];
#pragma unroll
    for (int j = 0; j < 8; ++j) Hacc[j] = (f32x4){0.f, 0.f, 0.f, 0.f};
    float g_dtraw = 0.f, g_A = 0.f, g_dtb = 0.f;
    {
        const int tid = opaque_tid(), lane = tid & 63, w = __builtin_amdgcn_readfirstlane(tid >> 6);
        for (int i = tid; i < 1536 + 384; i += 512) {
            const int j = i / 384, cc = i - j * 384, sec = cc >> 7, col = cc & 127, ch = sec == 0 ? h0 * 64 + col : (sec == 1 ? 4096 + g * 128 + col : 5120 + g * 128 + col);
            if (j < 4) ((LAS float*)(lds + SL_WTS))[i] = p.ssd_conv_w[j * 6144 + ch]; else ((LAS float*)(lds + SL_BIAS))[cc] = p.ssd_conv_b[ch]; }
        dma_raw(lds + SL_RAW, P, zsrc, rowbase, 0, c0, c1, c2, w, lane);
        if (w < 2) { const int hh = h0 + w; g_dtraw = G[(rowbase + lane) * G_LD + hh]; g_A = -expf(p.ssd_a_log[hh]); g_dtb = p.ssd_dt_bias[hh]; }
    }
#pragma unroll 1
    for (int c = 0; c < 32; ++c) {
        const int t0 = c * 64;
        WAIT_VM0(); BAR_LDS();
        {
            const int tid = opaque_tid(), lane = tid & 63, w = tid >> 6;
            const LAS unsigned char* rawl = lds + SL_RAW + (8 * w) * 768 + lane * 4; const LAS float* wts = (const LAS float*)(lds + SL_WTS) + 2 * lane; const LAS float* bia = (const LAS float*)(lds + SL_BIAS) + 2 * lane;
#pragma unroll
            for (int sec = 0; sec < 3; ++sec) {
                f32x2v wj[4];
#pragma unroll
                for (int j = 0; j < 4; ++j) wj[j] = *(const LAS f32x2v*)(wts + j * 384 + sec * 128);
                const f32x2v bj = *(const LAS f32x2v*)(bia + sec * 128);
                float x0[11], x1[11];
#pragma unroll
                for (int rr = 0; rr < 11; ++rr) { const unsigned u = *(const LAS unsigned*)(rawl + rr * 768 + sec * 256); x0[rr] = blo(u); x1[rr] = bhi(u); }
                unsigned pk[8];
#pragma unroll
                for (int t = 0; t < 8; ++t) {
                    const float a0 = silu_f(bj[0] + wj[0][0] * x0[t] + wj[1][0] * x0[t + 1] + wj[2][0] * x0[t + 2] + wj[3][0] * x0[t + 3]);
                    const float a1 = silu_f(bj[1] + wj[0][1] * x1[t] + wj[1][1] * x1[t + 1] + wj[2][1] * x1[t + 2] + wj[3][1] * x1[t + 3]);
                    pk[t] = pk_bf16(a0, a1);
                    if (sec >= 1) *(LAS unsigned*)(lds + (sec == 1 ? SL_BA : SL_CA) + ((8 * w + t) * 136 + 2 * lane) * 2) = pk[t];
                }
                if (sec <= 1) {
                    u32x4 ke, ko;
#pragma unroll
                    for (int t2 = 0; t2 < 4; ++t2) { ke[t2] = (pk[2 * t2] & 0xffffu) | (pk[2 * t2 + 1] << 16); ko[t2] = (pk[2 * t2] >> 16) | (pk[2 * t2 + 1] & 0xffff0000u); }
                    *(LAS u32x4*)(lds + (sec == 0 ? SL_XST : SL_BAT) + ((2 * lane) * 72 + 8 * w) * 2) = ke; *(LAS u32x4*)(lds + (sec == 0 ? SL_XST : SL_BAT) + ((2 * lane + 1) * 72 + 8 * w) * 2) = ko;
                }
            }
            if (c == 31 && w == 7) {
                float* convout = p.out + O_SSDC_P + (size_t)b * 3 * 6144 + 2 * lane;
#pragma unroll
                for (int j = 0; j < 3; ++j)
#pragma unroll
                    for (int sec = 0; sec < 3; ++sec) { if (sec == 0 || hp == 0) { const unsigned u = *(const LAS unsigned*)(lds + SL_RAW + ((64 + j) * 3 + sec) * 256 + lane * 4);
                        *(f32x2v*)(convout + j * 6144 + (sec == 0 ? h0 * 64 : (sec == 1 ? 4096 + g * 128 : 5120 + g * 128))) = (f32x2v){blo(u), bhi(u)}; } }
            }
        }
        BAR_LDS();
        {
            const int tid = opaque_tid(), lane = tid & 63, r = lane & 15, q = lane >> 4, w = __builtin_amdgcn_readfirstlane(tid >> 6);
            if (c < 31) dma_raw(lds + SL_RAW, P, zsrc, rowbase, t0 + 64, c0, c1, c2, w, lane);
            if (w < 2) {
                const float dt = softplus_f(g_dtraw + g_dtb);
                if (c < 31) g_dtraw = G[(rowbase + t0 + 64 + lane) * G_LD + h0 + w];
                float cs = g_A * dt;
#pragma unroll
                for (int d = 1; d < 64; d <<= 1) { const float n = __shfl_up(cs, d); if (lane >= d) cs += n; }
                ((LAS f32x2v*)(lds + SL_TOK))[w * 64 + lane] = (f32x2v){dt, cs}; if (lane == 63) ((LAS float*)(lds + SL_LAST))[w] = cs;
            } else {
#pragma unroll 1
                for (int job = w - 2; job < 10; job += 6) {
                    const int ti = job >= 6 ? 3 : (job >= 3 ? 2 : (job >= 1 ? 1 : 0)), si = job - (ti * (ti + 1)) / 2;
                    const LAS bf16_t* Ab = (const LAS bf16_t*)(lds + SL_CA) + (ti * 16 + r) * 136 + 8 * q; const LAS bf16_t* Bb = (const LAS bf16_t*)(lds + SL_BA) + (si * 16 + r) * 136 + 8 * q;
                    f32x4 acc = (f32x4){0.f, 0.f, 0.f, 0.f};
#pragma unroll
                    for (int kk = 0; kk < 4; ++kk) acc = MFMA16(*(const LAS bf16x8*)(Ab + kk * 32), *(const LAS bf16x8*)(Bb + kk * 32), acc);
                    LAS bf16_t* dst = (LAS bf16_t*)(lds + SL_CB) + (ti * 16 + 4 * q) * 72 + si * 16 + r;
#pragma unroll
                    for (int reg = 0; reg < 4; ++reg) dst[reg * 72] = (bf16_t)(pk_bf16(acc[reg], 0.f) & 0xffffu);
                }
            }
        }
        BAR_LDS();
        u32x4 zreg[2];
        {
            const int tid = opaque_tid();
#pragma unroll
            for (int it = 0; it < 2; ++it) { const int idx = tid + it * 512; zreg[it] = *(const u32x4*)(P + (rowbase + t0 + (idx >> 4)) * P_LD + C_ZS + h0 * 64 + (idx & 15) * 8); }
        }
        {
            const int tid = opaque_tid(), w = tid >> 6, lane = tid & 63, r = lane & 15, q = lane >> 4, hl = w >> 2, Pc = (w & 3) * 16 + r;
            const float Dh = p.ssd_d[h0 + hl];
            const LAS f32x2v* tk = (const LAS f32x2v*)(lds + SL_TOK) + hl * 64; const float last = ((const LAS float*)(lds + SL_LAST))[hl];
            const LAS bf16_t* XsP = (const LAS bf16_t*)(lds + SL_XST) + (hl * 64 + Pc) * 72;
            const LAS bf16_t* CaR = (const LAS bf16_t*)(lds + SL_CA) + r * 136 + 4 * q; const LAS bf16_t* CbR = (const LAS bf16_t*)(lds + SL_CB) + r * 72 + 8 * q;
            const LAS bf16_t* BtR = (const LAS bf16_t*)(lds + SL_BAT) + r * 72 + 8 * q;
            LAS bf16_t* ybE = (LAS bf16_t*)(lds + SL_YB) + (4 * q) * 136 + hl * 64 + Pc;
            bf16x8 Hb[4];
#pragma unroll
            for (int kp = 0; kp < 4; ++kp) Hb[kp] = pack2(Hacc[2 * kp], Hacc[2 * kp + 1]);
            bf16x8 xf[2], xw[2];
#pragma unroll
            for (int kp = 0; kp < 2; ++kp) { const u32x4 xv = *(const LAS u32x4*)(XsP + 32 * kp + 8 * q); xf[kp] = __builtin_bit_cast(bf16x8, xv);
                u32x4 xs;
#pragma unroll
                for (int e2 = 0; e2 < 4; ++e2) { const f32x2v ta = tk[32 * kp + 8 * q + 2 * e2], tb = tk[32 * kp + 8 * q + 2 * e2 + 1];
                    xs[e2] = pk_bf16(blo(xv[e2]) * (ta[0] * __expf(last - ta[1])), bhi(xv[e2]) * (tb[0] * __expf(last - tb[1]))); }
                xw[kp] = __builtin_bit_cast(bf16x8, xs); }
#pragma unroll
            for (int i = 0; i < 4; ++i) {
                f32x4 acc = (f32x4){0.f, 0.f, 0.f, 0.f};
#pragma unroll
                for (int kp = 0; kp < 4; ++kp) acc = MFMA16(LDP(CaR, 16 * i * 136 + 32 * kp), Hb[kp], acc);
#pragma unroll
                for (int reg = 0; reg < 4; ++reg) acc[reg] *= __expf(tk[16 * i + 4 * q + reg][1]);
                const int t = 16 * i + r; const float cum_t = tk[t][1];
#pragma unroll
                for (int kp = 0; kp < 2; ++kp) { if (kp <= (i >> 1)) {
                    const u32x4 cbv = *(const LAS u32x4*)(CbR + 16 * i * 72 + 32 * kp);
                    float lv[8];
#pragma unroll
                    for (int jj = 0; jj < 8; ++jj) { const int s = 32 * kp + 8 * q + jj; const f32x2v ts = tk[s]; const float cb = (jj & 1) ? bhi(cbv[jj >> 1]) : blo(cbv[jj >> 1]);
                        lv[jj] = s <= t ? cb * __expf(cum_t - ts[1]) * ts[0] : 0.f; }
                    const u32x4 lw = (u32x4){pk_bf16(lv[0], lv[1]), pk_bf16(lv[2], lv[3]), pk_bf16(lv[4], lv[5]), pk_bf16(lv[6], lv[7])};
                    acc = MFMA16(__builtin_bit_cast(bf16x8, lw), xf[kp], acc); } }
                const u32x2 xd = *(const LAS u32x2*)(XsP + 16 * i + 4 * q);
                acc[0] += blo(xd[0]) * Dh; acc[1] += bhi(xd[0]) * Dh; acc[2] += blo(xd[1]) * Dh; acc[3] += bhi(xd[1]) * Dh;
#pragma unroll
                for (int reg = 0; reg < 4; ++reg) ybE[(16 * i + reg) * 136] = (bf16_t)(pk_bf16(acc[reg], 0.f) & 0xffffu);
            }
            const float el = __expf(last);
#pragma unroll
            for (int j = 0; j < 8; ++j) { f32x4 acc = Hacc[j] * el;
                acc = MFMA16(*(const LAS bf16x8*)(BtR + 16 * j * 72), xw[0], acc); acc = MFMA16(*(const LAS bf16x8*)(BtR + 16 * j * 72 + 32), xw[1], acc);
                Hacc[j] = acc; }
        }
        BAR_LDS();
        {
            const int tid = opaque_tid();
#pragma unroll
            for (int it = 0; it < 2; ++it) { const int idx = tid + it * 512, t = idx >> 4, e8 = (idx & 15) * 8;
                const u32x4 yv = *(const LAS u32x4*)(lds + SL_YB + (t * 136 + e8) * 2);
                f32x4 o0, o1;
                o0[0] = blo(yv[0]) * silu_f(blo(zreg[it][0])); o0[1] = bhi(yv[0]) * silu_f(bhi(zreg[it][0])); o0[2] = blo(yv[1]) * silu_f(blo(zreg[it][1])); o0[3] = bhi(yv[1]) * silu_f(bhi(zreg[it][1]));
                o1[0] = blo(yv[2]) * silu_f(blo(zreg[it][2])); o1[1] = bhi(yv[2]) * silu_f(bhi(zreg[it][2])); o1[2] = blo(yv[3]) * silu_f(blo(zreg[it][3])); o1[3] = bhi(yv[3]) * silu_f(bhi(zreg[it][3]));
                float* up = Uo + (rowbase + t0 + t) * DM + h0 * 64 + e8; *(f32x4*)up = o0; *(f32x4*)(up + 4) = o1; }
        }
    }
    {
        const int tid = opaque_tid(), w = tid >> 6, lane = tid & 63, r = lane & 15, q = lane >> 4, hl = w >> 2, Pc = (w & 3) * 16 + r;
        float* Ho = p.out + O_SSD_P + ((size_t)(b * 64 + h0 + hl) * 64 + Pc) * 128 + 4 * q;
#pragma unroll
        for (int j = 0; j < 8; ++j) *(f32x4*)(Ho + 16 * j) = Hacc[j];
    }
}

__device__ __forceinline__ void phase_scan(const Params& p, LAS unsigned char* lds, const int qword = QCTR_WORD, const int item0 = 0, const int item_end = N_ITEMS) {
    LAS int* qslot = (LAS int*)(lds + LDS_MISC + 16);
    unsigned* qctr = (unsigned*)(p.ws + OFF_BAR) + qword;
    for (;;) {
        __syncthreads();
        if (threadIdx.x == 0) *qslot = item0 + (int)__hip_atomic_fetch_add(qctr, 1u, __ATOMIC_RELAXED, __HIP_MEMORY_SCOPE_AGENT);
        __syncthreads();
        const int item = __builtin_amdgcn_readfirstlane(*qslot);
        if (item >= item_end) break;
        if (item < N_GDN_P) gdn_chunk_item(p, lds, item >> 5, item & 31);
        else if (item < N_GDN_P + N_SSD_P) { const int i = item - N_GDN_P; ssd_chunk_item(p, lds, i >> 5, (i >> 2) & 7, i & 3); }
        else if (item < N_GDN_P + N_SSD_P + N_GDN_S) { const int i = item - N_GDN_P - N_SSD_P; gdn_item<true>(p, lds, i >> 5, i & 31); }
        else { const int i = item - N_GDN_P - N_SSD_P - N_GDN_S; ssd_item<true>(p, lds, i >> 6, i & 63); }
    }
}

__device__ __forceinline__ void phase_outproj_sample(const Params& p, LAS unsigned char* lds) {
    const int tid = threadIdx.x, wid = __builtin_amdgcn_readfirstlane(tid >> 6), lane = tid & 63, wr = wid >> 2, wc = wid & 3, fr = lane & 15, fq = lane >> 4;
    const int aoff = pg8::lds_byte(wr * 64 + fr, fq * 8), boff = pg8::lds_byte((wc & 1) * 64 + fr, fq * 8) + 16384 + (wc >> 1) * 16384;
    for (int u = blockIdx.x; u < 256; u += gridDim.x) {
        const int pn = u & 15, ks = u >> 4;
        const char* gA = (const char*)(p.ws + OFF_MIX) + ((size_t)64 * 128 + ks * 8) * 16384;
        const char* gB0 = (const char*)(p.ws + OFF_WOB) + ((size_t)(2 * pn) * 128 + ks * 8) * 16384; const char* gB1 = gB0 + (size_t)128 * 16384;
#define OS_ISSUE(kt, st) do { _Pragma("unroll") for (int pc = 0; pc < 6; ++pc) { const char* s_ = (pc < 2 ? gA : (pc < 4 ? gB0 : gB1)) + (size_t)(kt) * 16384 + (pc & 1) * 8192 + tid * 16; \
            __builtin_amdgcn_global_load_lds((const unsigned*)s_, (LAS unsigned*)(lds + (st) * 49152 + pc * 8192 + wid * 1024), 16, 0, 0); } } while (0)
        f32x4 acc[4][4];
#pragma unroll
        for (int m = 0; m < 4; ++m)
#pragma unroll
            for (int n = 0; n < 4; ++n) acc[m][n] = (f32x4){0.f, 0.f, 0.f, 0.f};
        OS_ISSUE(0, 0); OS_ISSUE(1, 1); OS_ISSUE(2, 2);
#pragma unroll
        for (int kt = 0; kt < 8; ++kt) {
            if (kt <= 5) asm volatile("s_waitcnt vmcnt(12)" ::: "memory"); else if (kt == 6) asm volatile("s_waitcnt vmcnt(6)" ::: "memory"); else asm volatile("s_waitcnt vmcnt(0)" ::: "memory");
            __builtin_amdgcn_s_barrier(); asm volatile("" ::: "memory");
            const LAS unsigned char* sb = lds + (kt % 3) * 49152;
            bf16x8 af[4][2], bfr[4][2];
#pragma unroll
            for (int m = 0; m < 4; ++m)
#pragma unroll
                for (int k = 0; k < 2; ++k) { af[m][k] = *(const LAS bf16x8*)(sb + aoff + m * 2048 + k * 1024); bfr[m][k] = *(const LAS bf16x8*)(sb + boff + m * 2048 + k * 1024); }
#pragma unroll
            for (int m = 0; m < 4; ++m)
#pragma unroll
                for (int n = 0; n < 4; ++n)
#pragma unroll
                    for (int k = 0; k < 2; ++k) acc[m][n] = __builtin_amdgcn_mfma_f32_16x16x32_bf16(bfr[n][k], af[m][k], acc[m][n], 0, 0, 0);
            asm volatile("s_waitcnt lgkmcnt(0)" ::: "memory"); __builtin_amdgcn_s_barrier(); asm volatile("" ::: "memory");
            if (kt + 3 < 8) OS_ISSUE(kt + 3, kt % 3);
        }
#undef OS_ISSUE
        float* Rp = (float*)(p.ws + OFF_RPART) + ((size_t)ks * NTS + wr * 64 + fr) * DM + pn * 256 + wc * 64 + 4 * fq;
#pragma unroll
        for (int m = 0; m < 4; ++m)
#pragma unroll
            for (int n = 0; n < 4; ++n) *(f32x4*)(Rp + (size_t)(m * 16) * DM + n * 16) = acc[m][n];
    }
    __syncthreads();
}

__device__ __forceinline__ void phase_ssdnorm(const Params& p) {
    const float* U = (const float*)(p.ws + OFF_U32); bf16_t* MIX = (bf16_t*)(p.ws + OFF_MIX);
    const int lane = threadIdx.x & 63, gw = blockIdx.x * 8 + (threadIdx.x >> 6), nw = gridDim.x * 8;
    for (int it = gw; it < NTOK * 8; it += nw) {
        const int row = it >> 3, g = it & 7; const size_t off = (size_t)row * DM + g * 512 + lane * 8;
        const f32x4 a = *(const f32x4*)(U + off), b = *(const f32x4*)(U + off + 4);
        const float ss = wave_sum(a[0] * a[0] + a[1] * a[1] + a[2] * a[2] + a[3] * a[3] + b[0] * b[0] + b[1] * b[1] + b[2] * b[2] + b[3] * b[3]);
        const float rs = rsqrtf(ss * (1.f / 512.f) + 1e-6f);
        const f32x4 wa = *(const f32x4*)(p.ssd_norm_w + g * 512 + lane * 8), wb = *(const f32x4*)(p.ssd_norm_w + g * 512 + lane * 8 + 4);
        u32x4 o; o[0] = cvt_pk_bf16(a[0] * rs * wa[0], a[1] * rs * wa[1]); o[1] = cvt_pk_bf16(a[2] * rs * wa[2], a[3] * rs * wa[3]);
        o[2] = cvt_pk_bf16(b[0] * rs * wb[0], b[1] * rs * wb[1]); o[3] = cvt_pk_bf16(b[2] * rs * wb[2], b[3] * rs * wb[3]);
        *(u32x4*)(MIX + tiled_off(row, g * 512 + lane * 8, MIXW)) = o;
    }
}

__device__ __forceinline__ void phase_ln(const Params& p) {
    const float* R = (const float*)(p.ws + OFF_R);
    const int lane = threadIdx.x & 63, gw = blockIdx.x * 8 + (threadIdx.x >> 6), nw = gridDim.x * 8;
    for (int row = gw; row < NTOK; row += nw) {
        const float* rr = R + (size_t)row * DM;
        f32x4 v[16]; float sum = 0.f;
        if (row < NTP) {
#pragma unroll
            for (int i = 0; i < 16; ++i) v[i] = *(const f32x4*)(rr + (i * 64 + lane) * 4);
        } else {
            const float* xr = p.x_sample + (size_t)(row - NTP) * DM; const float* pr = (const float*)(p.ws + OFF_RPART) + (size_t)(row - NTP) * DM;
#pragma unroll
            for (int i = 0; i < 16; ++i) v[i] = ALPHA * *(const f32x4*)(xr + (i * 64 + lane) * 4);
#pragma unroll 1
            for (int ks = 0; ks < 16; ++ks) {
#pragma unroll
                for (int i = 0; i < 16; ++i) v[i] += *(const f32x4*)(pr + (size_t)ks * NTS * DM + (i * 64 + lane) * 4); }
        }
#pragma unroll
        for (int i = 0; i < 16; ++i) sum += v[i][0] + v[i][1] + v[i][2] + v[i][3];
        const float mu = wave_sum(sum) * (1.f / 4096.f);
        float sq = 0.f;
#pragma unroll
        for (int i = 0; i < 16; ++i) { v[i] = v[i] - mu; sq += v[i][0] * v[i][0] + v[i][1] * v[i][1] + v[i][2] * v[i][2] + v[i][3] * v[i][3]; }
        const float rs = rsqrtf(wave_sum(sq) * (1.f / 4096.f) + 1e-5f);
        float* o = p.out + (row < NTP ? O_YP + (size_t)row * DM : O_YS + (size_t)(row - NTP) * DM);
#pragma unroll
        for (int i = 0; i < 16; ++i) { const int c = (i * 64 + lane) * 4; const f32x4 gg = *(const f32x4*)(p.ln_g + c), bb = *(const f32x4*)(p.ln_b + c);
            *(f32x4*)(o + c) = v[i] * rs * gg + bb; }
    }
}

template <int PH>
__global__ __launch_bounds__(512, 2) void mk_fwd(Params p) {
    extern __shared__ __attribute__((aligned(16))) unsigned char smem[];
    LAS unsigned char* lds = (LAS unsigned char*)smem;
    XcdBarrier bar;
    if (PH < 0) {
        if (threadIdx.x == 0) *(LAS u32x4*)(lds + LDS_MISC) = (u32x4){0u, 0u, 0u, 0u};
        __syncthreads();
        bar = xcd_barrier_post((unsigned*)(p.ws + OFF_BAR), (volatile LAS unsigned*)(lds + LDS_MISC));
    }
    if (PH < 0 || PH == 0) { phase_convert(p, lds); if (PROBE_REP == 1) { __syncthreads(); phase_convert(p, lds); } }
    if (PH < 0) xcd_barrier(bar);
    if (PH < 0 || PH == 1) {
        pg8::Gemm g{(const bf16_t*)(p.ws + OFF_XB), (const bf16_t*)(p.ws + OFF_WB), MPAD, NPAD, DM};
        pg8::StaticOrder S; S.init(MPAD, NPAD, (int)gridDim.x, (int)blockIdx.x, true);
        pg8::EpiProj E{(bf16_t*)(p.ws + OFF_P), (float*)(p.ws + OFF_G32)};
        pg8::gemm_phase<pg8::EpiProj, pg8::StaticOrder, true, true>(lds, g, S, E);
        if (PROBE_REP == 2) { __syncthreads(); pg8::gemm_phase<pg8::EpiProj, pg8::StaticOrder, true, true>(lds, g, S, E); }
    }
    if (PH < 0) xcd_barrier(bar);
    if (PH < 0 || PH == 2) { phase_scan(p, lds); if (PROBE_REP == 3) phase_scan(p, lds, QCTR_WORD + 64, 0); if (PROBE_REP == 4) phase_scan(p, lds, QCTR_WORD + 64, N_GDN_P + N_SSD_P); if (PROBE_REP == 6) phase_scan(p, lds, QCTR_WORD + 64, 0, N_GDN_P); if (PROBE_REP == 7) phase_scan(p, lds, QCTR_WORD + 64, N_GDN_P, N_GDN_P + N_SSD_P); }
    if (PH < 0) xcd_barrier(bar);
    if (PH < 0 || PH == 3) phase_ssdnorm(p);
    if (PH < 0) xcd_barrier(bar);
    if (PH < 0 || PH == 4) {
        phase_outproj_sample(p, lds);
        pg8::Gemm g{(const bf16_t*)(p.ws + OFF_MIX), (const bf16_t*)(p.ws + OFF_WOB), NTP, DM, MIXW};
        pg8::StaticOrder S; S.init(NTP, DM, (int)gridDim.x, (int)blockIdx.x);
        pg8::EpiOut E{(float*)(p.ws + OFF_R), p.x_prompt, p.x_sample};
        pg8::gemm_phase<pg8::EpiOut, pg8::StaticOrder, true, true>(lds, g, S, E);
        if (PROBE_REP == 5) { __syncthreads(); pg8::gemm_phase<pg8::EpiOut, pg8::StaticOrder, true, true>(lds, g, S, E); }
    }
    if (PH < 0) xcd_barrier(bar);
    if (PH < 0 || PH == 5) phase_ln(p);
}

template <int PH> static void launch_phase(const Params& p, int grid, hipStream_t stream) {
    static bool attr = false;
    if (!attr) { (void)hipFuncSetAttribute((const void*)mk_fwd<PH>, hipFuncAttributeMaxDynamicSharedMemorySize, LDS_BYTES); attr = true; }
    hipLaunchKernelGGL((mk_fwd<PH>), dim3(grid), dim3(512), LDS_BYTES, stream, p);
}

extern "C" void kernel_launch(void* const* d_in, const int* in_sizes, int n_in, void* d_out, int out_size, void* d_ws, size_t ws_size, hipStream_t stream) {
    (void)in_sizes; (void)n_in; (void)out_size;
    if (ws_size < WS_END) { fprintf(stderr, "workspace too small: %zu < %zu\n", ws_size, (size_t)WS_END); return; }
    Params p{};
    p.x_prompt = (const float*)d_in[0]; p.x_sample = (const float*)d_in[1]; p.state_ssd = (const float*)d_in[2]; p.state_ssd_conv = (const float*)d_in[3];
    p.state_gdn = (const float*)d_in[4]; p.state_gdn_conv = (const float*)d_in[5]; p.w_in = (const float*)d_in[6]; p.ssd_conv_w = (const float*)d_in[7];
    p.ssd_conv_b = (const float*)d_in[8]; p.ssd_dt_bias = (const float*)d_in[9]; p.ssd_a_log = (const float*)d_in[10]; p.ssd_d = (const float*)d_in[11];
    p.ssd_norm_w = (const float*)d_in[12]; p.gdn_conv_w = (const float*)d_in[13]; p.gdn_dt_bias = (const float*)d_in[14]; p.gdn_a_log = (const float*)d_in[15];
    p.gdn_norm_w = (const float*)d_in[16]; p.w_out = (const float*)d_in[17]; p.ln_g = (const float*)d_in[18]; p.ln_b = (const float*)d_in[19];
    p.out = (float*)d_out; p.ws = (unsigned char*)d_ws;
    static int grid = 0;
    if (!grid) { int dev = 0, cus = 0; (void)hipGetDevice(&dev); (void)hipDeviceGetAttribute(&cus, hipDeviceAttributeMultiprocessorCount, dev); grid = cus > 0 ? cus : 256; }
    (void)hipMemsetAsync(d_ws, 0, 16384, stream);
#if MK_FUSED
    launch_phase<-1>(p, grid, stream);
#else
    launch_phase<0>(p, grid, stream); launch_phase<1>(p, grid, stream); launch_phase<2>(p, grid, stream);
    launch_phase<3>(p, grid, stream); launch_phase<4>(p, grid, stream); launch_phase<5>(p, grid, stream);
#endif
}
```

Measured before the change: 3.101 ms.

## Split decode-sample scan into front conv phase and finer-grained state-update items

```diff
diff --git a/kernel.hip b/kernel.hip
--- a/kernel.hip
+++ b/kernel.hip
@@ -34,7 +34,8 @@
 constexpr size_t OFF_U32 = OFF_MIX + (size_t)MPAD * MIXW * 2;
 constexpr size_t OFF_R   = OFF_U32 + (size_t)MPAD * DM * 4;
 constexpr size_t OFF_RPART = OFF_R + (size_t)MPAD * DM * 4;
-constexpr size_t WS_END  = OFF_RPART + (size_t)16 * NTS * DM * 4;
+constexpr size_t OFF_SF  = OFF_RPART + (size_t)16 * NTS * DM * 4;
+constexpr size_t WS_END  = OFF_SF + (size_t)16 * 1024 * 1024;
 constexpr int QCTR_WORD = 3584;
 
 constexpr size_t O_YP = 0;
@@ -359,155 +360,109 @@
     tconv<false, false>(p.w_out, DM, (bf16_t*)(p.ws + OFF_WOB), MIXW, DM / 64, lds);
 }
 
-constexpr int N_GDN_P = 128, N_SSD_P = 128, N_GDN_S = 4096, N_SSD_S = 8192, N_ITEMS = N_GDN_P + N_SSD_P + N_GDN_S + N_SSD_S;
-constexpr int GA_LD = 388, GO_LD = 132, SA_LD = 324, SY_LD = 68;
-
-template <bool SAMPLE>
-__device__ __forceinline__ void gdn_item(const Params& p, LAS unsigned char* lds, const int b, const int h) {
-    LAS float* act = (LAS float*)lds;
-    LAS float* tok = (LAS float*)(lds + 64 * GA_LD * 4);
-    LAS float* obuf = (LAS float*)(lds + 64 * GA_LD * 4 + 1024);
-    const bf16_t* P = (const bf16_t*)(p.ws + OFF_P); const float* G = (const float*)(p.ws + OFF_G32); bf16_t* MIX = (bf16_t*)(p.ws + OFF_MIX);
-    const int tid = opaque_tid(), w = tid >> 6, lane = tid & 63, dgrp = lane >> 4, ecol = w * 16 + (lane & 15);
-    float s[32];
-    if (SAMPLE) { const float* S0 = p.state_gdn + (size_t)(b * 32 + h) * 16384;
-#pragma unroll
-        for (int i = 0; i < 32; ++i) s[i] = S0[(dgrp * 32 + i) * 128 + ecol]; }
-    else {
-#pragma unroll
-        for (int i = 0; i < 32; ++i) s[i] = 0.f; }
-    const int T = SAMPLE ? 1 : 64, NC = SAMPLE ? 1 : 32;
-    const size_t rowbase = SAMPLE ? (size_t)(NTP + b) : (size_t)b * 2048;
-    const float Aneg = -expf(p.gdn_a_log[h]), dtb = p.gdn_dt_bias[h];
-    float* convout = p.out + (SAMPLE ? O_GDNC_S : O_GDNC_P);
-    for (int c = 0; c < NC; ++c) {
-        const int t0 = c * 64;
-        for (int idx = tid; idx < T * 96; idx += 512) {
-            const int t = idx / 96, cq = idx - t * 96, col = cq * 4, ch = (col >> 7) * 4096 + h * 128 + (col & 127);
-            f32x4 a = (f32x4){0.f, 0.f, 0.f, 0.f};
-#pragma unroll
-            for (int j = 0; j < 4; ++j) {
-                const f32x4 wv = *(const f32x4*)(p.gdn_conv_w + j * 12288 + ch);
-                f32x4 rv = (f32x4){0.f, 0.f, 0.f, 0.f};
-                if (SAMPLE) { if (j < 3) rv = *(const f32x4*)(p.state_gdn_conv + ((size_t)b * 3 + j) * 12288 + ch); else rv = ldbf4(P + rowbase * P_LD + C_QKV + ch);
-                    if (j >= 1) *(f32x4*)(convout + ((size_t)b * 3 + (j - 1)) * 12288 + ch) = rv; }
-                else { const int tt = t0 + t - 3 + j; if (tt >= 0) rv = ldbf4(P + (rowbase + tt) * P_LD + C_QKV + ch);
-                    if (j == 3 && c == 31 && t >= 61) *(f32x4*)(convout + ((size_t)b * 3 + (t - 61)) * 12288 + ch) = rv; }
-                a += wv * rv;
-            }
-            f32x4 o; o[0] = silu_f(a[0]); o[1] = silu_f(a[1]); o[2] = silu_f(a[2]); o[3] = silu_f(a[3]);
-            *(LAS f32x4*)(act + t * GA_LD + col) = o;
-        }
-        __syncthreads();
+constexpr int N_GDN_P = 128, N_SSD_P = 128, N_GDN_S = 2048, N_SSD_S = 1024, N_ITEMS = N_GDN_P + N_SSD_P + N_GDN_S + N_SSD_S;
+constexpr int GO_LD = 132;
+constexpr size_t SF_SXA = 0;
+constexpr size_t SF_GQ  = SF_SXA + (size_t)NTS * 6144;
+constexpr size_t SF_SDT = SF_GQ + (size_t)NTS * 12288;
+constexpr size_t SF_SEA = SF_SDT + (size_t)NTS * 64;
+constexpr size_t SF_GB  = SF_SEA + (size_t)NTS * 64;
+constexpr size_t SF_GEG = SF_GB + (size_t)NTS * 32;
+constexpr size_t SF_GO  = SF_GEG + (size_t)NTS * 32;
+constexpr size_t SF_END = SF_GO + (size_t)NTS * 4096;
+
+__device__ __forceinline__ void phase_sample_front(const Params& p) {
+    const bf16_t* P = (const bf16_t*)(p.ws + OFF_P); const float* G = (const float*)(p.ws + OFF_G32); float* SF = (float*)(p.ws + OFF_SF);
+    const int tid = threadIdx.x, lane = tid & 63;
+    for (int item = blockIdx.x; item < NTS * 4; item += gridDim.x) {
+        const int tok = item >> 2, sec = item & 3; const size_t row = (size_t)(NTP + tok);
+        if (sec == 0) {
 #pragma unroll 1
-        for (int r = 0; r < 8; ++r) { const int t = w * 8 + r; if (t < T) {
-            LAS float* ar = act + t * GA_LD;
-            const float q0 = ar[lane], q1 = ar[64 + lane], k0 = ar[128 + lane], k1 = ar[192 + lane];
-            const float sq = wave_sum(q0 * q0 + q1 * q1), sk = wave_sum(k0 * k0 + k1 * k1);
-            const float rq = rsqrtf(sq + 1e-6f) * 0.08838834764831845f, rk = rsqrtf(sk + 1e-6f);
-            ar[lane] = q0 * rq; ar[64 + lane] = q1 * rq; ar[128 + lane] = k0 * rk; ar[192 + lane] = k1 * rk; } }
-        if (tid < T) { const size_t row = rowbase + t0 + tid; const float araw = G[row * G_LD + 96 + h], braw = G[row * G_LD + 64 + h];
-            tok[tid * 2] = sigmoid_f(braw); tok[tid * 2 + 1] = expf(Aneg * softplus_f(araw + dtb)); }
-        __syncthreads();
+            for (int i = 0; i < 3; ++i) { const int ch = (tid + i * 512) * 4;
+                f32x4 a = *(const f32x4*)(p.ssd_conv_b + ch);
+#pragma unroll
+                for (int j = 0; j < 4; ++j) { const f32x4 wv = *(const f32x4*)(p.ssd_conv_w + j * 6144 + ch);
+                    const f32x4 rv = j < 3 ? *(const f32x4*)(p.state_ssd_conv + ((size_t)tok * 3 + j) * 6144 + ch) : ldbf4(P + row * P_LD + C_XBC + ch);
+                    if (j >= 1) *(f32x4*)(p.out + O_SSDC_S + ((size_t)tok * 3 + (j - 1)) * 6144 + ch) = rv;
+                    a += wv * rv; }
+                *(f32x4*)(SF + SF_SXA + (size_t)tok * 6144 + ch) = (f32x4){silu_f(a[0]), silu_f(a[1]), silu_f(a[2]), silu_f(a[3])}; }
+            if (tid < 64) { const float dt = softplus_f(G[row * G_LD + tid] + p.ssd_dt_bias[tid]); SF[SF_SDT + tok * 64 + tid] = dt; SF[SF_SEA + tok * 64 + tid] = expf(-expf(p.ssd_a_log[tid]) * dt); }
+        } else {
+            const int gs = sec - 1;
 #pragma unroll 1
-        for (int t = 0; t < T; ++t) {
-            LAS float* ar = act + t * GA_LD;
-            const float beta = tok[t * 2], eg = tok[t * 2 + 1];
-            float kk[32], qq[32];
-#pragma unroll
-            for (int i = 0; i < 8; ++i) { const f32x4 kv = *(LAS f32x4*)(ar + 128 + dgrp * 32 + i * 4); kk[4 * i] = kv[0]; kk[4 * i + 1] = kv[1]; kk[4 * i + 2] = kv[2]; kk[4 * i + 3] = kv[3]; }
-            float ks = 0.f;
-#pragma unroll
-            for (int i = 0; i < 32; ++i) ks += kk[i] * s[i];
-            ks += __shfl_xor(ks, 16); ks += __shfl_xor(ks, 32);
-            const float vnew = beta * (ar[256 + ecol] - eg * ks);
-#pragma unroll
-            for (int i = 0; i < 8; ++i) { const f32x4 qv = *(LAS f32x4*)(ar + dgrp * 32 + i * 4); qq[4 * i] = qv[0]; qq[4 * i + 1] = qv[1]; qq[4 * i + 2] = qv[2]; qq[4 * i + 3] = qv[3]; }
-            float o = 0.f;
-#pragma unroll
-            for (int i = 0; i < 32; ++i) { s[i] = eg * s[i] + kk[i] * vnew; o += qq[i] * s[i]; }
-            o += __shfl_xor(o, 16); o += __shfl_xor(o, 32);
-            if (dgrp == 0) obuf[t * GO_LD + ecol] = o;
-        }
-        __syncthreads();
-#pragma unroll 1
-        for (int r = 0; r < 8; ++r) { const int t = w * 8 + r; if (t < T) {
-            const float o0 = obuf[t * GO_LD + lane], o1 = obuf[t * GO_LD + 64 + lane];
-            const float rs = rsqrtf(wave_sum(o0 * o0 + o1 * o1) * (1.f / 128.f) + 1e-6f);
-            const size_t row = rowbase + t0 + t;
-            const float z0 = bf2f(P[row * P_LD + C_ZG + h * 128 + lane]), z1 = bf2f(P[row * P_LD + C_ZG + h * 128 + 64 + lane]);
-            MIX[tiled_off((int)row, 4096 + h * 128 + lane, MIXW)] = f2bf(o0 * rs * p.gdn_norm_w[lane] * silu_f(z0));
-            MIX[tiled_off((int)row, 4096 + h * 128 + 64 + lane, MIXW)] = f2bf(o1 * rs * p.gdn_norm_w[64 + lane] * silu_f(z1)); } }
-        __syncthreads();
-    }
-    float* So = p.out + (SAMPLE ? O_GDN_S : O_GDN_P) + (size_t)(b * 32 + h) * 16384;
-#pragma unroll
-    for (int i = 0; i < 32; ++i) So[(dgrp * 32 + i) * 128 + ecol] = s[i];
-}
-
-template <bool SAMPLE>
-__device__ __forceinline__ void ssd_item(const Params& p, LAS unsigned char* lds, const int b, const int h) {
-    LAS float* act = (LAS float*)lds;
-    LAS float* tok = (LAS float*)(lds + 64 * SA_LD * 4);
-    LAS float* ybuf = (LAS float*)(lds + 64 * SA_LD * 4 + 1024);
-    const bf16_t* P = (const bf16_t*)(p.ws + OFF_P); const float* G = (const float*)(p.ws + OFF_G32); float* U = (float*)(p.ws + OFF_U32);
-    const int tid = opaque_tid(), w = tid >> 6, lane = tid & 63, pp = w * 8 + (lane >> 3), nch = lane & 7, g = h >> 3;
-    float hs[16];
-    if (SAMPLE) { const float* H0 = p.state_ssd + ((size_t)(b * 64 + h) * 64 + pp) * 128;
-#pragma unroll
-        for (int i = 0; i < 4; ++i) { const f32x4 v = *(const f32x4*)(H0 + i * 32 + nch * 4); hs[4 * i] = v[0]; hs[4 * i + 1] = v[1]; hs[4 * i + 2] = v[2]; hs[4 * i + 3] = v[3]; } }
-    else {
-#pragma unroll
-        for (int i = 0; i < 16; ++i) hs[i] = 0.f; }
-    const int T = SAMPLE ? 1 : 64, NC = SAMPLE ? 1 : 32;
-    const size_t rowbase = SAMPLE ? (size_t)(NTP + b) : (size_t)b * 2048;
-    const float Aneg = -expf(p.ssd_a_log[h]), dtb = p.ssd_dt_bias[h], Dh = p.ssd_d[h];
-    float* convout = p.out + (SAMPLE ? O_SSDC_S : O_SSDC_P);
-    for (int c = 0; c < NC; ++c) {
-        const int t0 = c * 64;
-        for (int idx = tid; idx < T * 80; idx += 512) {
-            const int t = idx / 80, cq = idx - t * 80, col = cq * 4;
-            const int ch = col < 64 ? h * 64 + col : (col < 192 ? 4096 + g * 128 + (col - 64) : 5120 + g * 128 + (col - 192));
-            const bool wr_state = (col < 64) || ((h & 7) == 0);
-            f32x4 a = *(const f32x4*)(p.ssd_conv_b + ch);
-#pragma unroll
-            for (int j = 0; j < 4; ++j) {
-                const f32x4 wv = *(const f32x4*)(p.ssd_conv_w + j * 6144 + ch);
-                f32x4 rv = (f32x4){0.f, 0.f, 0.f, 0.f};
-                if (SAMPLE) { if (j < 3) rv = *(const f32x4*)(p.state_ssd_conv + ((size_t)b * 3 + j) * 6144 + ch); else rv = ldbf4(P + rowbase * P_LD + C_XBC + ch);
-                    if (j >= 1 && wr_state) *(f32x4*)(convout + ((size_t)b * 3 + (j - 1)) * 6144 + ch) = rv; }
-                else { const int tt = t0 + t - 3 + j; if (tt >= 0) rv = ldbf4(P + (rowbase + tt) * P_LD + C_XBC + ch);
-                    if (j == 3 && c == 31 && t >= 61 && wr_state) *(f32x4*)(convout + ((size_t)b * 3 + (t - 61)) * 6144 + ch) = rv; }
-                a += wv * rv;
-            }
-            f32x4 o; o[0] = silu_f(a[0]); o[1] = silu_f(a[1]); o[2] = silu_f(a[2]); o[3] = silu_f(a[3]);
-            *(LAS f32x4*)(act + t * SA_LD + col) = o;
-        }
-        if (tid < T) { const size_t row = rowbase + t0 + tid; const float dt = softplus_f(G[row * G_LD + h] + dtb);
-            tok[tid * 2] = dt; tok[tid * 2 + 1] = expf(dt * Aneg); }
-        __syncthreads();
-#pragma unroll 1
-        for (int t = 0; t < T; ++t) {
-            LAS float* ar = act + t * SA_LD;
-            const float dt = tok[t * 2], eA = tok[t * 2 + 1];
-            const float xdt = ar[pp] * dt;
-            float y = 0.f;
-#pragma unroll
-            for (int i = 0; i < 4; ++i) { const f32x4 bv = *(LAS f32x4*)(ar + 64 + i * 32 + nch * 4), cv = *(LAS f32x4*)(ar + 192 + i * 32 + nch * 4);
-#pragma unroll
-                for (int j = 0; j < 4; ++j) { hs[4 * i + j] = eA * hs[4 * i + j] + xdt * bv[j]; y += cv[j] * hs[4 * i + j]; } }
-            y += __shfl_xor(y, 1); y += __shfl_xor(y, 2); y += __shfl_xor(y, 4);
-            if (nch == 0) ybuf[t * SY_LD + pp] = y;
-        }
-        __syncthreads();
-        for (int idx = tid; idx < T * 64; idx += 512) { const int t = idx >> 6, q = idx & 63; const size_t row = rowbase + t0 + t;
-            const float z = bf2f(P[row * P_LD + C_ZS + h * 64 + q]);
-            U[row * DM + h * 64 + q] = (ybuf[t * SY_LD + q] + act[t * SA_LD + q] * Dh) * silu_f(z); }
-        __syncthreads();
-    }
-    float* Ho = p.out + (SAMPLE ? O_SSD_S : O_SSD_P) + ((size_t)(b * 64 + h) * 64 + pp) * 128;
-#pragma unroll
-    for (int i = 0; i < 4; ++i) { f32x4 v; v[0] = hs[4 * i]; v[1] = hs[4 * i + 1]; v[2] = hs[4 * i + 2]; v[3] = hs[4 * i + 3]; *(f32x4*)(Ho + i * 32 + nch * 4) = v; }
+            for (int i = 0; i < 2; ++i) { const int cl = (tid + i * 512) * 4, ch = gs * 4096 + cl;
+                f32x4 a = (f32x4){0.f, 0.f, 0.f, 0.f};
+#pragma unroll
+                for (int j = 0; j < 4; ++j) { const f32x4 wv = *(const f32x4*)(p.gdn_conv_w + j * 12288 + ch);
+                    const f32x4 rv = j < 3 ? *(const f32x4*)(p.state_gdn_conv + ((size_t)tok * 3 + j) * 12288 + ch) : ldbf4(P + row * P_LD + C_QKV + ch);
+                    if (j >= 1) *(f32x4*)(p.out + O_GDNC_S + ((size_t)tok * 3 + (j - 1)) * 12288 + ch) = rv;
+                    a += wv * rv; }
+                f32x4 o = (f32x4){silu_f(a[0]), silu_f(a[1]), silu_f(a[2]), silu_f(a[3])};
+                if (gs < 2) {
+                    float ss = o[0] * o[0] + o[1] * o[1] + o[2] * o[2] + o[3] * o[3];
+                    ss += __shfl_xor(ss, 1); ss += __shfl_xor(ss, 2); ss += __shfl_xor(ss, 4); ss += __shfl_xor(ss, 8); ss += __shfl_xor(ss, 16);
+                    const float rn = rsqrtf(ss + 1e-6f) * (gs == 0 ? 0.08838834764831845f : 1.f); o = o * rn; }
+                *(f32x4*)(SF + SF_GQ + (size_t)tok * 12288 + ch) = o; }
+            if (gs == 0 && tid < 32) { const float araw = G[row * G_LD + 96 + tid], braw = G[row * G_LD + 64 + tid];
+                SF[SF_GB + tok * 32 + tid] = sigmoid_f(braw); SF[SF_GEG + tok * 32 + tid] = expf(-expf(p.gdn_a_log[tid]) * softplus_f(araw + p.gdn_dt_bias[tid])); }
+        }
+    }
+    (void)lane;
+}
+
+__device__ __forceinline__ void ssd_sample_item(const Params& p, const int tok, const int g) {
+    const float* SF = (const float*)(p.ws + OFF_SF); const bf16_t* P = (const bf16_t*)(p.ws + OFF_P);
+    const int tid = opaque_tid(), w = tid >> 6, lane = tid & 63, half = lane >> 5, nq = lane & 31, h = g * 8 + w;
+    const f32x4 B4 = *(const f32x4*)(SF + SF_SXA + (size_t)tok * 6144 + 4096 + g * 128 + nq * 4), C4 = *(const f32x4*)(SF + SF_SXA + (size_t)tok * 6144 + 5120 + g * 128 + nq * 4);
+    const float xs_mine = SF[SF_SXA + (size_t)tok * 6144 + h * 64 + lane], dt = SF[SF_SDT + tok * 64 + h], eA = SF[SF_SEA + tok * 64 + h];
+    const float z = bf2f(P[(size_t)(NTP + tok) * P_LD + C_ZS + h * 64 + lane]);
+    const float xdt_mine = xs_mine * dt;
+    const float* Hin = p.state_ssd + ((size_t)(tok * 64 + h) * 64 + 32 * half) * 128 + nq * 4; float* Hout = p.out + O_SSD_S + ((size_t)(tok * 64 + h) * 64 + 32 * half) * 128 + nq * 4;
+    float y_mine = 0.f;
+    f32x4 buf[2][8];
+#pragma unroll
+    for (int i = 0; i < 8; ++i) buf[0][i] = *(const f32x4*)(Hin + (size_t)i * 128);
+#pragma unroll
+    for (int bb = 0; bb < 4; ++bb) {
+        if (bb < 3) {
+#pragma unroll
+            for (int i = 0; i < 8; ++i) buf[(bb + 1) & 1][i] = *(const f32x4*)(Hin + (size_t)((bb + 1) * 8 + i) * 128); }
+#pragma unroll
+        for (int i = 0; i < 8; ++i) { const int it = bb * 8 + i;
+            const float xdt = __shfl(xdt_mine, it + 32 * half);
+            const f32x4 hn = eA * buf[bb & 1][i] + xdt * B4;
+            *(f32x4*)(Hout + (size_t)it * 128) = hn;
+            float y = hn[0] * C4[0] + hn[1] * C4[1] + hn[2] * C4[2] + hn[3] * C4[3];
+            y += __shfl_xor(y, 1); y += __shfl_xor(y, 2); y += __shfl_xor(y, 4); y += __shfl_xor(y, 8); y += __shfl_xor(y, 16);
+            y_mine = (nq == it) ? y : y_mine; }
+    }
+    ((float*)(p.ws + OFF_U32))[(size_t)(NTP + tok) * DM + h * 64 + lane] = (y_mine + xs_mine * p.ssd_d[h]) * silu_f(z);
+}
+__device__ __forceinline__ void gdn_sample_item(const Params& p, const int tok, const int hp) {
+    const float* SF = (const float*)(p.ws + OFF_SF); float* SFo = (float*)(p.ws + OFF_SF);
+    const int tid = opaque_tid(), w = tid >> 6, lane = tid & 63, dg = lane >> 3, e4 = lane & 7, h = hp * 2 + (w >> 2), es = w & 3;
+    const float* Sin = p.state_gdn + ((size_t)(tok * 32 + h) * 128 + dg * 16) * 128 + es * 32 + e4 * 4; float* Sout = p.out + O_GDN_S + ((size_t)(tok * 32 + h) * 128 + dg * 16) * 128 + es * 32 + e4 * 4;
+    f32x4 S[16];
+#pragma unroll
+    for (int i = 0; i < 16; ++i) S[i] = *(const f32x4*)(Sin + (size_t)i * 128);
+    const float* qp = SF + SF_GQ + (size_t)tok * 12288 + h * 128 + dg * 16; const float* kp = qp + 4096;
+    f32x4 q4[4], k4[4];
+#pragma unroll
+    for (int i = 0; i < 4; ++i) { q4[i] = *(const f32x4*)(qp + 4 * i); k4[i] = *(const f32x4*)(kp + 4 * i); }
+    const f32x4 v4 = *(const f32x4*)(SF + SF_GQ + (size_t)tok * 12288 + 8192 + h * 128 + es * 32 + e4 * 4);
+    const float beta = SF[SF_GB + tok * 32 + h], eg = SF[SF_GEG + tok * 32 + h];
+    f32x4 ks = (f32x4){0.f, 0.f, 0.f, 0.f};
+#pragma unroll
+    for (int i = 0; i < 16; ++i) ks += k4[i >> 2][i & 3] * S[i];
+#pragma unroll
+    for (int c = 0; c < 4; ++c) { ks[c] += __shfl_xor(ks[c], 8); ks[c] += __shfl_xor(ks[c], 16); ks[c] += __shfl_xor(ks[c], 32); }
+    const f32x4 vn = beta * (v4 - eg * ks);
+    f32x4 o = (f32x4){0.f, 0.f, 0.f, 0.f};
+#pragma unroll
+    for (int i = 0; i < 16; ++i) { S[i] = eg * S[i] + k4[i >> 2][i & 3] * vn; *(f32x4*)(Sout + (size_t)i * 128) = S[i]; o += q4[i >> 2][i & 3] * S[i]; }
+#pragma unroll
+    for (int c = 0; c < 4; ++c) { o[c] += __shfl_xor(o[c], 8); o[c] += __shfl_xor(o[c], 16); o[c] += __shfl_xor(o[c], 32); }
+    if (dg == 0) *(f32x4*)(SFo + SF_GO + (size_t)tok * 4096 + h * 128 + es * 32 + e4 * 4) = o;
 }
 
 typedef __bf16 bf16x2_t __attribute__((ext_vector_type(2)));
@@ -546,7 +501,7 @@
 }
 
 constexpr int GL_RAW = 0, GL_QA = 52224, GL_KA = 69632, GL_OB = GL_KA  , GL_KAT = 87040, GL_WL = 105472, GL_AB = 122880, GL_QK = 132096,
-              GL_ADT = 141312, GL_TF = 145408, GL_TOK = 147456, GL_SSQ = 148480, GL_LAST = 148992, GL_WTS = 149056;
+              GL_ADT = 141312, GL_TF = 145408, GL_TOK = 147456, GL_SSQ = 148480, GL_LAST = 148992, GL_WTS = 149056, GL_TOK2 = 155200;
 __device__ __forceinline__ void gdn_chunk_item(const Params& p, LAS unsigned char* lds, const int b, const int h) {
     const bf16_t* P = (const bf16_t*)(p.ws + OFF_P); const float* G = (const float*)(p.ws + OFF_G32); bf16_t* MIX = (bf16_t*)(p.ws + OFF_MIX);
     const bf16_t* zsrc = (const bf16_t*)(p.ws + OFF_XB) + (size_t)NTOK * DM;
@@ -567,7 +522,8 @@
 #pragma unroll 1
     for (int c = 0; c < 32; ++c) {
         const int t0 = c * 64;
-        WAIT_VM0(); BAR_LDS();
+        if (c == 0) WAIT_VM0(); else asm volatile("s_waitcnt vmcnt(2)" ::: "memory");
+        BAR_LDS();
         {
             const int tid = opaque_tid(), lane = tid & 63, w = tid >> 6;
             const LAS unsigned char* rawl = lds + GL_RAW + (8 * w) * 768 + lane * 4; const LAS float* wts = (const LAS float*)(lds + GL_WTS) + 2 * lane;
@@ -616,6 +572,8 @@
                 for (int d = 1; d < 64; d <<= 1) { const float n = __shfl_up(cs, d); if (lane >= d) cs += n; }
                 f32x4 tv; tv[0] = rsqrtf(ssq[lane * 2] + 1e-6f) * 0.08838834764831845f; tv[1] = rsqrtf(ssq[lane * 2 + 1] + 1e-6f); tv[2] = beta; tv[3] = cs;
                 ((LAS f32x4*)(lds + GL_TOK))[lane] = tv; if (lane == 63) *(LAS float*)(lds + GL_LAST) = cs;
+                const float lastv = __shfl(cs, 63), ec = __expf(cs);
+                ((LAS f32x4*)(lds + GL_TOK2))[lane] = (f32x4){tv[0] * ec, tv[1] * __expf(lastv - cs), beta, tv[1] * beta * ec};
             }
         }
         BAR_LDS();
@@ -662,7 +620,7 @@
         f32x4 U[4];
         {
             const int tid = opaque_tid(), w = tid >> 6, lane = tid & 63, r = lane & 15, q = lane >> 4, E = w * 16 + r;
-            const LAS f32x4* tq = (const LAS f32x4*)(lds + GL_TOK) + 4 * q;
+            const LAS f32x4* tq = (const LAS f32x4*)(lds + GL_TOK2) + 4 * q;
             const LAS bf16_t* RvE = (const LAS bf16_t*)(lds + GL_RAW) + ((4 * q) * 3 + 2) * 128 + E; const LAS bf16_t* KaE = (const LAS bf16_t*)(lds + GL_KA) + (4 * q) * 136 + E;
             const LAS bf16_t* AbR = (const LAS bf16_t*)(lds + GL_AB) + r * 72 + 4 * q;
             const LAS u32x2* TfL = (const LAS u32x2*)(lds + GL_TF) + lane;
@@ -678,7 +636,7 @@
                 for (int k = 0; k < 7; ++k) xr[k] = bf2f(RvE[(16 * i + k) * 384]);
 #pragma unroll
                 for (int reg = 0; reg < 4; ++reg) { const f32x4 tt = tq[16 * i + reg];
-                    au[reg] = silu_f(w0 * xr[reg] + w1 * xr[reg + 1] + w2 * xr[reg + 2] + w3 * xr[reg + 3]) * tt[2]; aw[reg] = bf2f(KaE[(16 * i + reg) * 136]) * (tt[1] * tt[2] * __expf(tt[3])); }
+                    au[reg] = silu_f(w0 * xr[reg] + w1 * xr[reg + 1] + w2 * xr[reg + 2] + w3 * xr[reg + 3]) * tt[2]; aw[reg] = bf2f(KaE[(16 * i + reg) * 136]) * tt[3]; }
                 if (i >= 1) { const bf16x8 a = LDP(AbR, 16 * i * 72); au = MFMA16(a, __builtin_bit_cast(bf16x8, XU[0]), au); aw = MFMA16(a, __builtin_bit_cast(bf16x8, XW[0]), aw); }
                 if (i == 3) { const bf16x8 a = LDP(AbR, 48 * 72 + 32); au = MFMA16(a, __builtin_bit_cast(bf16x8, XU[1]), au); aw = MFMA16(a, __builtin_bit_cast(bf16x8, XW[1]), aw); }
                 const u32x2 tf = TfL[i * 64]; const u32x4 ta = (u32x4){tf[0], tf[1], 0u, 0u};
@@ -702,7 +660,7 @@
         }
         {
             const int tid = opaque_tid(), w = tid >> 6, lane = tid & 63, r = lane & 15, q = lane >> 4, E = w * 16 + r;
-            const LAS f32x4* tq = (const LAS f32x4*)(lds + GL_TOK) + 4 * q;
+            const LAS f32x4* tq = (const LAS f32x4*)(lds + GL_TOK2) + 4 * q;
             const LAS bf16_t* WlR = (const LAS bf16_t*)(lds + GL_WL) + r * 136 + 4 * q; const LAS bf16_t* QaR = (const LAS bf16_t*)(lds + GL_QA) + r * 136 + 4 * q;
             const LAS bf16_t* QkR = (const LAS bf16_t*)(lds + GL_QK) + r * 72 + 4 * q; const LAS bf16_t* KtR = (const LAS bf16_t*)(lds + GL_KAT) + r * 72 + 4 * q;
             LAS bf16_t* obE = (LAS bf16_t*)(lds + GL_OB) + (4 * q) * 136 + E;
@@ -721,7 +679,7 @@
 #pragma unroll
                 for (int kp = 0; kp < 4; ++kp) acc = MFMA16(LDP(QaR, 16 * i * 136 + 32 * kp), Sb[kp], acc);
 #pragma unroll
-                for (int reg = 0; reg < 4; ++reg) { const f32x4 tt = tq[16 * i + reg]; acc[reg] *= tt[0] * __expf(tt[3]); vs[i][reg] = vn[i][reg] * (tt[1] * __expf(last - tt[3])); }
+                for (int reg = 0; reg < 4; ++reg) { const f32x4 tt = tq[16 * i + reg]; acc[reg] *= tt[0]; vs[i][reg] = vn[i][reg] * tt[1]; }
                 oo[i] = acc; }
             bf16x8 Vn[2], Vs[2];
             Vn[0] = pack2(vn[0], vn[1]); Vn[1] = pack2(vn[2], vn[3]); Vs[0] = pack2(vs[0], vs[1]); Vs[1] = pack2(vs[2], vs[3]);
@@ -794,7 +752,8 @@
 #pragma unroll 1
     for (int c = 0; c < 32; ++c) {
         const int t0 = c * 64;
-        WAIT_VM0(); BAR_LDS();
+        if (c == 0) WAIT_VM0(); else asm volatile("s_waitcnt vmcnt(6)" ::: "memory");
+        BAR_LDS();
         {
             const int tid = opaque_tid(), lane = tid & 63, w = tid >> 6;
             const LAS unsigned char* rawl = lds + SL_RAW + (8 * w) * 768 + lane * 4; const LAS float* wts = (const LAS float*)(lds + SL_WTS) + 2 * lane; const LAS float* bia = (const LAS float*)(lds + SL_BIAS) + 2 * lane;
@@ -841,7 +800,8 @@
                 float cs = g_A * dt;
 #pragma unroll
                 for (int d = 1; d < 64; d <<= 1) { const float n = __shfl_up(cs, d); if (lane >= d) cs += n; }
-                ((LAS f32x2v*)(lds + SL_TOK))[w * 64 + lane] = (f32x2v){dt, cs}; if (lane == 63) ((LAS float*)(lds + SL_LAST))[w] = cs;
+                const float lastv = __shfl(cs, 63);
+                ((LAS f32x4*)(lds + SL_TOK))[w * 64 + lane] = (f32x4){dt, cs, __expf(cs), dt * __expf(lastv - cs)}; if (lane == 63) ((LAS float*)(lds + SL_LAST))[w] = cs;
             } else {
 #pragma unroll 1
                 for (int job = w - 2; job < 10; job += 6) {
@@ -866,7 +826,7 @@
         {
             const int tid = opaque_tid(), w = tid >> 6, lane = tid & 63, r = lane & 15, q = lane >> 4, hl = w >> 2, Pc = (w & 3) * 16 + r;
             const float Dh = p.ssd_d[h0 + hl];
-            const LAS f32x2v* tk = (const LAS f32x2v*)(lds + SL_TOK) + hl * 64; const float last = ((const LAS float*)(lds + SL_LAST))[hl];
+            const LAS f32x4* tk = (const LAS f32x4*)(lds + SL_TOK) + hl * 64; const float last = ((const LAS float*)(lds + SL_LAST))[hl];
             const LAS bf16_t* XsP = (const LAS bf16_t*)(lds + SL_XST) + (hl * 64 + Pc) * 72;
             const LAS bf16_t* CaR = (const LAS bf16_t*)(lds + SL_CA) + r * 136 + 4 * q; const LAS bf16_t* CbR = (const LAS bf16_t*)(lds + SL_CB) + r * 72 + 8 * q;
             const LAS bf16_t* BtR = (const LAS bf16_t*)(lds + SL_BAT) + r * 72 + 8 * q;
@@ -879,8 +839,8 @@
             for (int kp = 0; kp < 2; ++kp) { const u32x4 xv = *(const LAS u32x4*)(XsP + 32 * kp + 8 * q); xf[kp] = __builtin_bit_cast(bf16x8, xv);
                 u32x4 xs;
 #pragma unroll
-                for (int e2 = 0; e2 < 4; ++e2) { const f32x2v ta = tk[32 * kp + 8 * q + 2 * e2], tb = tk[32 * kp + 8 * q + 2 * e2 + 1];
-                    xs[e2] = pk_bf16(blo(xv[e2]) * (ta[0] * __expf(last - ta[1])), bhi(xv[e2]) * (tb[0] * __expf(last - tb[1]))); }
+                for (int e2 = 0; e2 < 4; ++e2) { const float wa = tk[32 * kp + 8 * q + 2 * e2][3], wb = tk[32 * kp + 8 * q + 2 * e2 + 1][3];
+                    xs[e2] = pk_bf16(blo(xv[e2]) * wa, bhi(xv[e2]) * wb); }
                 xw[kp] = __builtin_bit_cast(bf16x8, xs); }
 #pragma unroll
             for (int i = 0; i < 4; ++i) {
@@ -888,14 +848,14 @@
 #pragma unroll
                 for (int kp = 0; kp < 4; ++kp) acc = MFMA16(LDP(CaR, 16 * i * 136 + 32 * kp), Hb[kp], acc);
 #pragma unroll
-                for (int reg = 0; reg < 4; ++reg) acc[reg] *= __expf(tk[16 * i + 4 * q + reg][1]);
+                for (int reg = 0; reg < 4; ++reg) acc[reg] *= tk[16 * i + 4 * q + reg][2];
                 const int t = 16 * i + r; const float cum_t = tk[t][1];
 #pragma unroll
                 for (int kp = 0; kp < 2; ++kp) { if (kp <= (i >> 1)) {
                     const u32x4 cbv = *(const LAS u32x4*)(CbR + 16 * i * 72 + 32 * kp);
                     float lv[8];
 #pragma unroll
-                    for (int jj = 0; jj < 8; ++jj) { const int s = 32 * kp + 8 * q + jj; const f32x2v ts = tk[s]; const float cb = (jj & 1) ? bhi(cbv[jj >> 1]) : blo(cbv[jj >> 1]);
+                    for (int jj = 0; jj < 8; ++jj) { const int s = 32 * kp + 8 * q + jj; const f32x4 ts = tk[s]; const float cb = (jj & 1) ? bhi(cbv[jj >> 1]) : blo(cbv[jj >> 1]);
                         lv[jj] = s <= t ? cb * __expf(cum_t - ts[1]) * ts[0] : 0.f; }
                     const u32x4 lw = (u32x4){pk_bf16(lv[0], lv[1]), pk_bf16(lv[2], lv[3]), pk_bf16(lv[4], lv[5]), pk_bf16(lv[6], lv[7])};
                     acc = MFMA16(__builtin_bit_cast(bf16x8, lw), xf[kp], acc); } }
@@ -941,8 +901,8 @@
         if (item >= item_end) break;
         if (item < N_GDN_P) gdn_chunk_item(p, lds, item >> 5, item & 31);
         else if (item < N_GDN_P + N_SSD_P) { const int i = item - N_GDN_P; ssd_chunk_item(p, lds, i >> 5, (i >> 2) & 7, i & 3); }
-        else if (item < N_GDN_P + N_SSD_P + N_GDN_S) { const int i = item - N_GDN_P - N_SSD_P; gdn_item<true>(p, lds, i >> 5, i & 31); }
-        else { const int i = item - N_GDN_P - N_SSD_P - N_GDN_S; ssd_item<true>(p, lds, i >> 6, i & 63); }
+        else if (item < N_GDN_P + N_SSD_P + N_GDN_S) { const int i = item - N_GDN_P - N_SSD_P; gdn_sample_item(p, i >> 4, i & 15); }
+        else { const int i = item - N_GDN_P - N_SSD_P - N_GDN_S; ssd_sample_item(p, i >> 3, i & 7); }
     }
 }
 
@@ -1003,6 +963,15 @@
         o[2] = cvt_pk_bf16(b[0] * rs * wb[0], b[1] * rs * wb[1]); o[3] = cvt_pk_bf16(b[2] * rs * wb[2], b[3] * rs * wb[3]);
         *(u32x4*)(MIX + tiled_off(row, g * 512 + lane * 8, MIXW)) = o;
     }
+    const float* GO = (const float*)(p.ws + OFF_SF) + SF_GO; const bf16_t* P = (const bf16_t*)(p.ws + OFF_P);
+    for (int it = gw; it < NTS * 32; it += nw) {
+        const int tok = it >> 5, h = it & 31;
+        const float o0 = GO[(size_t)tok * 4096 + h * 128 + lane], o1 = GO[(size_t)tok * 4096 + h * 128 + 64 + lane];
+        const float rs = rsqrtf(wave_sum(o0 * o0 + o1 * o1) * (1.f / 128.f) + 1e-6f);
+        const size_t prow = (size_t)(NTP + tok) * P_LD + C_ZG + h * 128;
+        MIX[tiled_off(NTP + tok, 4096 + h * 128 + lane, MIXW)] = f2bf(o0 * rs * p.gdn_norm_w[lane] * silu_f(bf2f(P[prow + lane])));
+        MIX[tiled_off(NTP + tok, 4096 + h * 128 + 64 + lane, MIXW)] = f2bf(o1 * rs * p.gdn_norm_w[64 + lane] * silu_f(bf2f(P[prow + 64 + lane])));
+    }
 }
 
 __device__ __forceinline__ void phase_ln(const Params& p) {
@@ -1057,7 +1026,7 @@
         if (PROBE_REP == 2) { __syncthreads(); pg8::gemm_phase<pg8::EpiProj, pg8::StaticOrder, true, true>(lds, g, S, E); }
     }
     if (PH < 0) xcd_barrier(bar);
-    if (PH < 0 || PH == 2) { phase_scan(p, lds); if (PROBE_REP == 3) phase_scan(p, lds, QCTR_WORD + 64, 0); if (PROBE_REP == 4) phase_scan(p, lds, QCTR_WORD + 64, N_GDN_P + N_SSD_P); if (PROBE_REP == 6) phase_scan(p, lds, QCTR_WORD + 64, 0, N_GDN_P); if (PROBE_REP == 7) phase_scan(p, lds, QCTR_WORD + 64, N_GDN_P, N_GDN_P + N_SSD_P); }
+    if (PH < 0 || PH == 2) { phase_sample_front(p); if (PH < 0) xcd_barrier(bar); else __syncthreads(); phase_scan(p, lds); if (PROBE_REP == 3) phase_scan(p, lds, QCTR_WORD + 64, 0); if (PROBE_REP == 4) phase_scan(p, lds, QCTR_WORD + 64, N_GDN_P + N_SSD_P); if (PROBE_REP == 6) phase_scan(p, lds, QCTR_WORD + 64, 0, N_GDN_P); if (PROBE_REP == 7) phase_scan(p, lds, QCTR_WORD + 64, N_GDN_P, N_GDN_P + N_SSD_P); }
     if (PH < 0) xcd_barrier(bar);
     if (PH < 0 || PH == 3) phase_ssdnorm(p);
     if (PH < 0) xcd_barrier(bar);
```

Measured after the change: 2.926 ms. 1.06x faster.
